# Performance work log

Hardware: AMD Instinct MI355X
Metric: run time of the kernel (lower is better)

## Reference

```python
"""Hybrid parallel-branch trunk for a flow-matching generator over latent tokens.

Inputs: x (BATCH, SEQ, D_MODEL) latent tokens on a GRID_W-wide grid (row = t // GRID_W, col = t % GRID_W);
c (BATCH, D_MODEL) per-sample conditioning; ctx (BATCH, CTX_LEN, D_MODEL) un-noised context prefix tokens;
c_ctx (D_MODEL,) learned context modulation vector; per-layer weights stacked on a leading DEPTH axis.
Each layer: adaLN-modulated sandwich-normed parallel mixer block (bidirectional RWKV-7, bidirectional gated
DeltaNet, bidirectional GLA, windowed GQA with sinks; branches merged by per-channel sigmoid gates),
then an adaLN-modulated sandwich-normed SwiGLU. Output: latent stream (BATCH, SEQ, D_MODEL).
"""
import math
import jax, jax.numpy as jnp
from jax import lax

D_MODEL = 1024
BATCH = 8
SEQ = 4096
DEPTH = 2

CTX_LEN = 256
GRID_W = 64
F32 = jnp.float32
NORM_EPS = 1e-6

N_BRANCH = 4
BRANCH_W = D_MODEL // N_BRANCH

A_HD = 64
A_HEADS = BRANCH_W // A_HD
A_W = A_HEADS * A_HD
A_DECAY_R = 32
A_AAA_R = 32
A_GATE_R = 64
A_GN_EPS = 64e-5
A_COLS = (A_W, A_W, A_W, A_DECAY_R, A_DECAY_R, A_AAA_R, A_AAA_R, A_GATE_R)
A_IN = sum(A_COLS)

B_DK = 64
B_DV = 64
B_HEADS = BRANCH_W // B_DV
B_QK = B_HEADS * B_DK
B_VW = B_HEADS * B_DV
B_CONV = 7
B_CHUNK = 64
B_COLS = (B_QK, B_QK, B_VW, B_HEADS, B_HEADS, B_HEADS, B_HEADS, B_VW)
B_IN = sum(B_COLS)

C_DV = 64
C_HEADS = BRANCH_W // C_DV
C_DK = C_DV // 2
C_QK = C_HEADS * C_DK
C_VW = C_HEADS * C_DV
C_GATE_R = 16
C_GATE_NORM = 16.0
C_CHUNK = 64
C_COLS = (C_QK, C_QK, C_VW, C_GATE_R, C_GATE_R, C_VW)
C_IN = sum(C_COLS)

D_HD = 64
D_HEADS = BRANCH_W // D_HD
D_KV_HEADS = 2
WINDOW = 128
BLOCK = 128
ROPE_BASE = 10000.0
D_COLS = (D_HEADS * D_HD, D_KV_HEADS * D_HD, D_KV_HEADS * D_HD)
D_IN = sum(D_COLS)

MIXER_COLS = (A_IN, B_IN, C_IN, D_IN, N_BRANCH * D_MODEL)
IN_WIDTH = sum(MIXER_COLS)
FFN_HIDDEN = ((8 * D_MODEL + 3 * 256 - 1) // (3 * 256)) * 256


def _split(t, sizes):
    cuts, acc = [], 0
    for s in sizes[:-1]:
        acc += s
        cuts.append(acc)
    return jnp.split(t, cuts, axis=-1)


def _rms(x, g, eps=NORM_EPS):
    xf = x.astype(F32)
    y = xf * lax.rsqrt(jnp.mean(xf * xf, axis=-1, keepdims=True) + eps)
    return y * g.astype(F32)


def _l2norm(x):
    return x * lax.rsqrt(jnp.sum(x * x, axis=-1, keepdims=True) + 1e-6)


def _centred_shift(x):
    xp = jnp.pad(x, ((0, 0), (1, 1), (0, 0)))
    return 0.5 * (xp[:, :-2] + xp[:, 2:])


def _centred_dwconv(x, w):
    k = w.shape[0]
    return lax.conv_general_dilated(x, w[:, None, :].astype(x.dtype), window_strides=(1,),
                                    padding=[(k // 2, k // 2)], dimension_numbers=('NWC', 'WIO', 'NWC'),
                                    feature_group_count=x.shape[-1])


def _to_chunks(t, c):
    b, n = t.shape[:2]
    return jnp.swapaxes(t.reshape(b, n // c, c, *t.shape[2:]), 2, 3)


def _from_chunks(t):
    t = jnp.swapaxes(t, 2, 3)
    return t.reshape(t.shape[0], -1, *t.shape[3:])


def _dir_fn(d):
    return (lambda t: jnp.flip(t, axis=1)) if d == 1 else (lambda t: t)


def _rwkv7_inputs(p, mu, w0, w2, a0, a2, g2, k_k, k_a):
    b, t, _ = p.shape
    xm = p + (_centred_shift(p) - p) * mu
    r, k, v, xwf, xwb, xaf, xab, xg = _split(xm, A_COLS)
    hd = lambda z: z.reshape(b, t, A_HEADS, A_HD)
    gate = jax.nn.sigmoid(xg) @ g2
    kk = _l2norm(hd(k * k_k))
    dirs = []
    for d, (xw, xa) in enumerate(((xwf, xaf), (xwb, xab))):
        w_raw = w0[d] + jnp.tanh(xw) @ w2[d]
        decay = jnp.exp(-jnp.exp(-jax.nn.softplus(-w_raw) - 0.5))
        a = jax.nn.sigmoid(a0[d] + xa @ a2[d])
        kd = k * (1.0 + (a - 1.0) * k_a)
        dirs.append((hd(decay), hd(kd), hd(a)))
    return hd(r), hd(v), kk, gate, dirs


def _rwkv7_scan(inputs, d, s0, reverse):
    r, v, kk, _, dirs = inputs
    decay, kd, a = dirs[d]

    def step(s, inp):
        r_t, w_t, k_t, v_t, kk_t, a_t = inp
        sa = jnp.einsum('bhvk,bhk->bhv', s, kk_t)
        s = (s * w_t[:, :, None, :] - sa[..., None] * (kk_t * a_t)[:, :, None, :]
             + v_t[..., None] * k_t[:, :, None, :])
        return s, jnp.einsum('bhvk,bhk->bhv', s, r_t)

    xs = tuple(jnp.moveaxis(z, 1, 0) for z in (r, decay, kd, v, kk, a))
    s, y = lax.scan(step, s0, xs, reverse=reverse)
    return s, jnp.moveaxis(y, 0, 1)


def _rwkv7_output(y, inputs, r_k, ln_g, ln_b):
    r, v, _, gate, dirs = inputs
    b, t = y.shape[:2]
    mean = jnp.mean(y, axis=-1, keepdims=True)
    var = jnp.mean(jnp.square(y - mean), axis=-1, keepdims=True)
    yn = ((y - mean) * lax.rsqrt(var + A_GN_EPS)).reshape(b, t, A_W) * ln_g + ln_b
    bonus = sum(jnp.sum(r * kd * r_k, axis=-1, keepdims=True) * v for (_, kd, _) in dirs)
    return (yn + bonus.reshape(b, t, A_W)) * gate


def _rwkv7_mixer(pa, ca, mu, w0, w2, a0, a2, g2, k_k, k_a, r_k, ln_g, ln_b, with_ctx):
    lat = _rwkv7_inputs(pa, mu, w0, w2, a0, a2, g2, k_k, k_a)
    ctx = _rwkv7_inputs(ca, mu, w0, w2, a0, a2, g2, k_k, k_a)
    y_lat, y_ctx = 0.0, 0.0
    for d in range(2):
        s0 = jnp.zeros((pa.shape[0], A_HEADS, A_HD, A_HD), F32)
        s_c, yc = _rwkv7_scan(ctx, d, s0, d == 1)
        _, yl = _rwkv7_scan(lat, d, s_c, d == 1)
        y_lat, y_ctx = y_lat + yl, y_ctx + yc
    out = _rwkv7_output(y_lat, lat, r_k, ln_g, ln_b)
    out_c = _rwkv7_output(y_ctx, ctx, r_k, ln_g, ln_b) if with_ctx else None
    return out, out_c


def _gdn_inputs(p, conv_w, a_log, dt_bias):
    b, t, _ = p.shape
    q, k, v, bf, bb, af, ab, g = _split(p, B_COLS)
    qkv = jax.nn.silu(_centred_dwconv(jnp.concatenate([q, k, v], axis=-1), conv_w))
    q, k, v = _split(qkv, (B_QK, B_QK, B_VW))
    q = _l2norm(q.reshape(b, t, B_HEADS, B_DK)) * (B_DK ** -0.5)
    k = _l2norm(k.reshape(b, t, B_HEADS, B_DK))
    v = v.reshape(b, t, B_HEADS, B_DV)
    dirs = []
    for d, (bx, ax) in enumerate(((bf, af), (bb, ab))):
        beta = jax.nn.sigmoid(bx)
        log_decay = -jnp.exp(a_log[d]) * jax.nn.softplus(ax + dt_bias[d])
        dirs.append((beta, log_decay))
    return q, k, v, g, dirs


def _gdn_chunked(q, k, v, beta, g, s0):
    c = B_CHUNK
    q, k, v = _to_chunks(q, c), _to_chunks(k, c), _to_chunks(v, c)
    beta, g = _to_chunks(beta, c), _to_chunks(g, c)
    gc = jnp.cumsum(g, axis=-1)
    causal = jnp.tril(jnp.ones((c, c), bool))
    strict = jnp.tril(jnp.ones((c, c), bool), -1)
    decay = jnp.exp(jnp.where(causal, gc[..., :, None] - gc[..., None, :], -jnp.inf))
    lmat = jnp.where(strict, beta[..., :, None] * jnp.einsum('bnhid,bnhjd->bnhij', k, k) * decay, 0.0)
    m = lmat + jnp.eye(c, dtype=F32)
    u = lax.linalg.triangular_solve(m, v * beta[..., None], left_side=True, lower=True, unit_diagonal=True)
    w = lax.linalg.triangular_solve(m, k * (beta * jnp.exp(gc))[..., None], left_side=True, lower=True,
                                    unit_diagonal=True)
    attn = jnp.einsum('bnhid,bnhjd->bnhij', q, k) * decay
    q_in = q * jnp.exp(gc)[..., None]
    k_st = k * jnp.exp(gc[..., -1:] - gc)[..., None]
    dec_last = jnp.exp(gc[..., -1])

    def step(s, inp):
        qi, ki, ui, wi, ai, di = inp
        v_new = ui - jnp.einsum('bhcd,bhde->bhce', wi, s)
        o = jnp.einsum('bhcd,bhde->bhce', qi, s) + jnp.einsum('bhij,bhje->bhie', ai, v_new)
        s = s * di[..., None, None] + jnp.einsum('bhcd,bhce->bhde', ki, v_new)
        return s, o

    xs = tuple(jnp.moveaxis(z, 1, 0) for z in (q_in, k_st, u, w, attn, dec_last))
    s, o = lax.scan(step, s0, xs)
    return s, _from_chunks(jnp.moveaxis(o, 0, 1))


def _gdn_mixer(pb, cb, conv_w, a_log, dt_bias, norm_g, with_ctx):
    lat = _gdn_inputs(pb, conv_w, a_log, dt_bias)
    ctx = _gdn_inputs(cb, conv_w, a_log, dt_bias)
    y_lat, y_ctx = 0.0, 0.0
    for d in range(2):
        f = _dir_fn(d)
        s0 = jnp.zeros((pb.shape[0], B_HEADS, B_DK, B_DV), F32)
        s_c, oc = _gdn_chunked(f(ctx[0]), f(ctx[1]), f(ctx[2]), f(ctx[4][d][0]), f(ctx[4][d][1]), s0)
        _, ol = _gdn_chunked(f(lat[0]), f(lat[1]), f(lat[2]), f(lat[4][d][0]), f(lat[4][d][1]), s_c)
        y_lat, y_ctx = y_lat + f(ol), y_ctx + f(oc)

    def finish(y, gate):
        b, t = y.shape[:2]
        return (_rms(y, norm_g) * jax.nn.silu(gate.reshape(b, t, B_HEADS, B_DV))).reshape(b, t, B_VW)

    return finish(y_lat, lat[3]), (finish(y_ctx, ctx[3]) if with_ctx else None)


def _gla_inputs(p, gw2, gb):
    b, t, _ = p.shape
    q, k, v, gf, gbk, g = _split(p, C_COLS)
    q = q.reshape(b, t, C_HEADS, C_DK) * (C_DK ** -0.5)
    k = k.reshape(b, t, C_HEADS, C_DK)
    v = v.reshape(b, t, C_HEADS, C_DV)
    logg = [(jax.nn.log_sigmoid(xg @ gw2[d] + gb[d]) / C_GATE_NORM).reshape(b, t, C_HEADS, C_DK)
            for d, xg in enumerate((gf, gbk))]
    return q, k, v, g, logg


def _gla_chunked(q, k, v, lg, s0):
    c = C_CHUNK
    q, k, v, lg = (_to_chunks(z, c) for z in (q, k, v, lg))
    bcum = jnp.cumsum(lg, axis=3)
    ref = bcum[:, :, :, c // 2:c // 2 + 1]
    causal = jnp.tril(jnp.ones((c, c), bool))
    a = jnp.einsum('bnhid,bnhjd->bnhij', q * jnp.exp(bcum - ref), k * jnp.exp(ref - bcum))
    o_intra = jnp.einsum('bnhij,bnhje->bnhie', jnp.where(causal, a, 0.0), v)
    b_last = bcum[:, :, :, -1:]
    q_in = q * jnp.exp(bcum)
    k_st = k * jnp.exp(b_last - bcum)
    dec_last = jnp.exp(b_last[:, :, :, 0])

    def step(s, inp):
        qi, ki, vi, di = inp
        o = jnp.einsum('bhcd,bhde->bhce', qi, s)
        s = s * di[..., None] + jnp.einsum('bhcd,bhce->bhde', ki, vi)
        return s, o

    xs = tuple(jnp.moveaxis(z, 1, 0) for z in (q_in, k_st, v, dec_last))
    s, o_inter = lax.scan(step, s0, xs)
    return s, _from_chunks(o_intra + jnp.moveaxis(o_inter, 0, 1))


def _gla_mixer(pc, cc, gw2, gb, norm_g, with_ctx):
    lat = _gla_inputs(pc, gw2, gb)
    ctx = _gla_inputs(cc, gw2, gb)
    y_lat, y_ctx = 0.0, 0.0
    for d in range(2):
        f = _dir_fn(d)
        s0 = jnp.zeros((pc.shape[0], C_HEADS, C_DK, C_DV), F32)
        s_c, oc = _gla_chunked(f(ctx[0]), f(ctx[1]), f(ctx[2]), f(ctx[4][d]), s0)
        _, ol = _gla_chunked(f(lat[0]), f(lat[1]), f(lat[2]), f(lat[4][d]), s_c)
        y_lat, y_ctx = y_lat + f(ol), y_ctx + f(oc)

    def finish(y, gate):
        b, t = y.shape[:2]
        return (_rms(y, norm_g) * jax.nn.silu(gate.reshape(b, t, C_HEADS, C_DV))).reshape(b, t, C_VW)

    return finish(y_lat, lat[3]), (finish(y_ctx, ctx[3]) if with_ctx else None)


def _axial_rope(x, rows, cols):
    half = x.shape[-1] // 2
    quarter = half // 2
    inv = ROPE_BASE ** (-jnp.arange(quarter, dtype=F32) / quarter)

    def rot(xa, pos):
        ang = pos[:, None] * inv[None, :]
        cos, sin = jnp.cos(ang)[None, :, None, :], jnp.sin(ang)[None, :, None, :]
        x1, x2 = xa[..., :quarter], xa[..., quarter:]
        return jnp.concatenate([x1 * cos - x2 * sin, x1 * sin + x2 * cos], axis=-1)

    return jnp.concatenate([rot(x[..., :half], rows), rot(x[..., half:], cols)], axis=-1)


def _window_attention(q, k, v, kc, vc, sink):
    b, s, h, hd = q.shape
    nb, grp, lc = s // BLOCK, h // D_KV_HEADS, kc.shape[1]
    scale = hd ** -0.5
    qb = q.reshape(b, nb, BLOCK, D_KV_HEADS, grp, hd)

    def band(t):
        tp = jnp.pad(t, ((0, 0), (BLOCK, BLOCK), (0, 0), (0, 0)))
        return jnp.concatenate([tp[:, o:o + s].reshape(b, nb, BLOCK, D_KV_HEADS, hd)
                                for o in (0, BLOCK, 2 * BLOCK)], axis=2)

    kb, vb = band(k), band(v)
    qpos = jnp.arange(s).reshape(nb, BLOCK)
    kpos = (jnp.arange(nb) * BLOCK - BLOCK)[:, None] + jnp.arange(3 * BLOCK)[None, :]
    valid = ((jnp.abs(qpos[:, :, None] - kpos[:, None, :]) <= WINDOW)
             & (kpos >= 0)[:, None, :] & (kpos < s)[:, None, :])
    s_loc = jnp.einsum('bnqhgd,bnkhd->bnhgqk', qb, kb) * scale
    s_loc = jnp.where(valid[None, :, None, None], s_loc, -jnp.inf)
    s_ctx = jnp.einsum('bnqhgd,bkhd->bnhgqk', qb, kc) * scale
    sink_col = jnp.broadcast_to(sink.reshape(D_KV_HEADS, grp)[:, :, None, None], s_ctx.shape[:-1] + (1,))
    prob = jax.nn.softmax(jnp.concatenate([s_ctx, s_loc, sink_col], axis=-1), axis=-1)
    o = (jnp.einsum('bnhgqk,bkhd->bnqhgd', prob[..., :lc], vc)
         + jnp.einsum('bnhgqk,bnkhd->bnqhgd', prob[..., lc:lc + 3 * BLOCK], vb))
    return o.reshape(b, s, h * hd)


def _context_attention(qc, kc, vc, sink):
    b, lc, h, hd = qc.shape
    grp = h // D_KV_HEADS
    qg = qc.reshape(b, lc, D_KV_HEADS, grp, hd)
    sc = jnp.einsum('bqhgd,bkhd->bhgqk', qg, kc) * (hd ** -0.5)
    sink_col = jnp.broadcast_to(sink.reshape(D_KV_HEADS, grp)[:, :, None, None], sc.shape[:-1] + (1,))
    prob = jax.nn.softmax(jnp.concatenate([sc, sink_col], axis=-1), axis=-1)
    return jnp.einsum('bhgqk,bkhd->bqhgd', prob[..., :lc], vc).reshape(b, lc, h * hd)


def _attn_mixer(pd, cd, sink, rows, cols, with_ctx):
    def heads(p):
        b, t, _ = p.shape
        q, k, v = _split(p, D_COLS)
        return (q.reshape(b, t, D_HEADS, D_HD), k.reshape(b, t, D_KV_HEADS, D_HD),
                v.reshape(b, t, D_KV_HEADS, D_HD))

    q, k, v = heads(pd)
    qc, kc, vc = heads(cd)
    q, k = _axial_rope(q, rows, cols), _axial_rope(k, rows, cols)
    sink = sink.astype(F32)
    y = _window_attention(q, k, v, kc, vc, sink)
    yc = _context_attention(qc, kc, vc, sink) if with_ctx else None
    return y, yc


def _merge(ys, gate_pre, gate_b, w_branch, w_out):
    acc = 0.0
    for i, y in enumerate(ys):
        g = jax.nn.sigmoid(gate_pre[..., i * D_MODEL:(i + 1) * D_MODEL] + gate_b[i])
        acc = acc + g * (y @ w_branch[i])
    return acc @ w_out


def _mixer_block(h, hc, w_in, gate_b, w_branch, w_out,
                 rwkv_mu, rwkv_w0, rwkv_w2, rwkv_a0, rwkv_a2, rwkv_g2, rwkv_kk, rwkv_ka, rwkv_rk,
                 rwkv_ln_g, rwkv_ln_b, gdn_conv, gdn_a_log, gdn_dt_bias, gdn_norm_g,
                 gla_gw2, gla_gb, gla_norm_g, attn_sink, rows, cols, with_ctx):
    p = (h @ w_in).astype(F32)
    pc = (hc @ w_in).astype(F32)
    pa, pb, pg, pd, gl = _split(p, MIXER_COLS)
    ca, cb, cg, cd, gcx = _split(pc, MIXER_COLS)
    ya, yac = _rwkv7_mixer(pa, ca, rwkv_mu, rwkv_w0, rwkv_w2, rwkv_a0, rwkv_a2, rwkv_g2, rwkv_kk, rwkv_ka,
                           rwkv_rk, rwkv_ln_g, rwkv_ln_b, with_ctx)
    yb, ybc = _gdn_mixer(pb, cb, gdn_conv, gdn_a_log, gdn_dt_bias, gdn_norm_g, with_ctx)
    yg, ygc = _gla_mixer(pg, cg, gla_gw2, gla_gb, gla_norm_g, with_ctx)
    yd, ydc = _attn_mixer(pd, cd, attn_sink, rows, cols, with_ctx)
    out = _merge((ya, yb, yg, yd), gl, gate_b, w_branch, w_out)
    out_c = _merge((yac, ybc, ygc, ydc), gcx, gate_b, w_branch, w_out) if with_ctx else None
    return out, out_c


def _swiglu(h, w1, w2):
    gt, up = jnp.split(h @ w1, 2, axis=-1)
    return (jax.nn.silu(gt) * up) @ w2


def setup_inputs(seed: int = 0) -> dict:
    key = jax.random.key(seed)
    ks = iter(jax.random.split(key, 48))
    nrm = lambda shape, s: jax.random.normal(next(ks), shape, F32) * s
    L = DEPTH
    dt = jnp.exp(jax.random.uniform(next(ks), (L, 2, B_HEADS), F32, math.log(1e-3), math.log(1e-1)))
    return {
        'x': nrm((BATCH, SEQ, D_MODEL), 1.0),
        'c': nrm((BATCH, D_MODEL), 1.0),
        'ctx': nrm((BATCH, CTX_LEN, D_MODEL), 1.0),
        'c_ctx': nrm((D_MODEL,), 1.0),
        'ada_w': nrm((L, D_MODEL, 6 * D_MODEL), 0.5 * D_MODEL ** -0.5),
        'ada_b': nrm((L, 6 * D_MODEL), 0.01),
        'norm_g': 1.0 + nrm((L, 4, D_MODEL), 0.02),
        'w_in': nrm((L, D_MODEL, IN_WIDTH), D_MODEL ** -0.5),
        'gate_b': nrm((L, N_BRANCH, D_MODEL), 0.01),
        'w_branch': nrm((L, N_BRANCH, BRANCH_W, D_MODEL), BRANCH_W ** -0.5),
        'w_out': nrm((L, D_MODEL, D_MODEL), D_MODEL ** -0.5),
        'rwkv_mu': jax.random.uniform(next(ks), (L, A_IN), F32),
        'rwkv_w0': nrm((L, 2, A_W), 0.5),
        'rwkv_w2': nrm((L, 2, A_DECAY_R, A_W), A_DECAY_R ** -0.5),
        'rwkv_a0': nrm((L, 2, A_W), 0.5),
        'rwkv_a2': nrm((L, 2, A_AAA_R, A_W), A_AAA_R ** -0.5),
        'rwkv_g2': nrm((L, A_GATE_R, A_W), A_GATE_R ** -0.5),
        'rwkv_kk': 0.85 + nrm((L, A_W), 0.05),
        'rwkv_ka': 1.0 + nrm((L, A_W), 0.05),
        'rwkv_rk': nrm((L, A_HEADS, A_HD), 0.1),
        'rwkv_ln_g': 1.0 + nrm((L, A_W), 0.02),
        'rwkv_ln_b': nrm((L, A_W), 0.01),
        'gdn_conv': nrm((L, B_CONV, 2 * B_QK + B_VW), B_CONV ** -0.5),
        'gdn_a_log': jnp.log(jax.random.uniform(next(ks), (L, 2, B_HEADS), F32, 1.0, 16.0)),
        'gdn_dt_bias': dt + jnp.log(-jnp.expm1(-dt)),
        'gdn_norm_g': 1.0 + nrm((L, B_DV), 0.02),
        'gla_gw2': nrm((L, 2, C_GATE_R, C_QK), C_GATE_R ** -0.5),
        'gla_gb': nrm((L, 2, C_QK), 0.1),
        'gla_norm_g': 1.0 + nrm((L, C_DV), 0.02),
        'attn_sink': nrm((L, D_HEADS), 0.5),
        'ffn_w1': nrm((L, D_MODEL, 2 * FFN_HIDDEN), D_MODEL ** -0.5),
        'ffn_w2': nrm((L, FFN_HIDDEN, D_MODEL), FFN_HIDDEN ** -0.5),
    }


def reference(x, c, ctx, c_ctx, ada_w, ada_b, norm_g, w_in, gate_b, w_branch, w_out,
              rwkv_mu, rwkv_w0, rwkv_w2, rwkv_a0, rwkv_a2, rwkv_g2, rwkv_kk, rwkv_ka, rwkv_rk,
              rwkv_ln_g, rwkv_ln_b, gdn_conv, gdn_a_log, gdn_dt_bias, gdn_norm_g,
              gla_gw2, gla_gb, gla_norm_g, attn_sink, ffn_w1, ffn_w2):
    n_rows = x.shape[1] // GRID_W
    rows = jnp.repeat(jnp.arange(n_rows, dtype=F32), GRID_W)
    cols = jnp.tile(jnp.arange(GRID_W, dtype=F32), n_rows)
    xc = ctx
    for l in range(DEPTH):
        last = l == DEPTH - 1
        mod = (jax.nn.silu(c) @ ada_w[l] + ada_b[l])[:, None, :]
        mod_c = (jax.nn.silu(c_ctx) @ ada_w[l] + ada_b[l])[None, None, :]
        sh1, sc1, g1, sh2, sc2, g2 = jnp.split(mod, 6, axis=-1)
        csh1, csc1, cg1, csh2, csc2, cg2 = jnp.split(mod_c, 6, axis=-1)
        ng = norm_g[l]
        h = (_rms(x, ng[0]) * (1.0 + sc1) + sh1).astype(x.dtype)
        hc = (_rms(xc, ng[0]) * (1.0 + csc1) + csh1).astype(xc.dtype)
        y, yc = _mixer_block(h, hc, w_in[l], gate_b[l], w_branch[l], w_out[l],
                             rwkv_mu[l], rwkv_w0[l], rwkv_w2[l], rwkv_a0[l], rwkv_a2[l], rwkv_g2[l],
                             rwkv_kk[l], rwkv_ka[l], rwkv_rk[l], rwkv_ln_g[l], rwkv_ln_b[l],
                             gdn_conv[l], gdn_a_log[l], gdn_dt_bias[l], gdn_norm_g[l],
                             gla_gw2[l], gla_gb[l], gla_norm_g[l], attn_sink[l], rows, cols, not last)
        x = x + (g1 * _rms(y, ng[1])).astype(x.dtype)
        h = (_rms(x, ng[2]) * (1.0 + sc2) + sh2).astype(x.dtype)
        x = x + (g2 * _rms(_swiglu(h, ffn_w1[l], ffn_w2[l]), ng[3])).astype(x.dtype)
        if not last:
            xc = xc + (cg1 * _rms(yc, ng[1])).astype(xc.dtype)
            hc = (_rms(xc, ng[2]) * (1.0 + csc2) + csh2).astype(xc.dtype)
            xc = xc + (cg2 * _rms(_swiglu(hc, ffn_w1[l], ffn_w2[l]), ng[3])).astype(xc.dtype)
    return x
```

## Files before the change

kernel.hip:

```cpp
#include <hip/hip_runtime.h>
#include <hip/hip_cooperative_groups.h>
#include <cstdio>
namespace cg = cooperative_groups;

typedef unsigned short u16;
using bf16x8 = __attribute__((ext_vector_type(8))) short;
using f32x4 = __attribute__((ext_vector_type(4))) float;

#define DM 1024
#define NBATCH 8
#define SEQ 4096
#define LC 256
#define TPB 4352
#define NROWS 34816
#define PST 3328
#define YST 1792
#define FH 2816
#define INW 7408
#define NTHR 512
#define PA 0
#define PB 960
#define PC 2000
#define PD 2800
#define NPHASE 21

struct Params {
  const float *x, *c, *ctx, *c_ctx, *ada_w, *ada_b, *norm_g, *w_in, *gate_b, *w_branch, *w_out,
      *rwkv_mu, *rwkv_w0, *rwkv_w2, *rwkv_a0, *rwkv_a2, *rwkv_g2, *rwkv_kk, *rwkv_ka, *rwkv_rk, *rwkv_ln_g,
      *rwkv_ln_b, *gdn_conv, *gdn_a_log, *gdn_dt_bias, *gdn_norm_g, *gla_gw2, *gla_gb, *gla_norm_g, *attn_sink,
      *ffn_w1, *ffn_w2;
  float* out;
  unsigned char* ws;
};

constexpr size_t SZ_WL = 36700160;
constexpr size_t OW_IN = 0;
constexpr size_t OW_G = OW_IN + (size_t)PST * 1024 * 2;
constexpr size_t OW_B = OW_G + (size_t)4096 * 1024 * 2;
constexpr size_t OW_O = OW_B + (size_t)4 * 1024 * 256 * 2;
constexpr size_t OW_1 = OW_O + (size_t)1024 * 1024 * 2;
constexpr size_t OW_2 = OW_1 + (size_t)5632 * 1024 * 2;
static_assert(OW_2 + (size_t)1024 * FH * 2 == SZ_WL, "weights size");
constexpr size_t SZ_ACT = (size_t)NROWS * DM * 2;
constexpr size_t OFF_W = 0;
constexpr size_t OFF_XC = OFF_W + 2 * SZ_WL;
constexpr size_t OFF_MODP = OFF_XC + (size_t)NBATCH * LC * DM * 4;
constexpr size_t OFF_MOD = OFF_MODP + (size_t)2 * 8 * 9 * 6144 * 4;
constexpr size_t OFF_BC = OFF_MOD + (size_t)2 * 9 * 6144 * 4;
constexpr size_t OFF_H = OFF_BC + (size_t)NROWS * 8 * 4;
constexpr size_t OFF_YS = OFF_H + SZ_ACT;
constexpr size_t OFF_BIG = OFF_YS + (size_t)NROWS * YST * 2;
constexpr size_t WS_END = OFF_BIG + (size_t)NROWS * PST * 2;
static_assert(WS_END <= (size_t)536870912, "ws too large");

__device__ __forceinline__ int launder_tid() { int t = threadIdx.x; asm volatile("" : "+v"(t)); return t; }
#define TIDX (launder_tid())
__device__ __forceinline__ u16 f2bf(float f) {
  unsigned u = __float_as_uint(f);
  u += 0x7fffu + ((u >> 16) & 1u);
  return (u16)(u >> 16);
}
__device__ __forceinline__ float bf2f(u16 h) { return __uint_as_float(((unsigned)h) << 16); }
__device__ __forceinline__ unsigned pack2(float a, float b) { return (unsigned)f2bf(a) | ((unsigned)f2bf(b) << 16); }
__device__ __forceinline__ float sigm(float x) { return 1.f / (1.f + __expf(-x)); }
__device__ __forceinline__ float siluf(float x) { return x / (1.f + __expf(-x)); }
__device__ __forceinline__ float softplusf(float x) { return fmaxf(x, 0.f) + log1pf(__expf(-fabsf(x))); }
__device__ __forceinline__ float wsum(float v) {
#pragma unroll
  for (int o = 32; o > 0; o >>= 1) v += __shfl_xor(v, o);
  return v;
}
template <int CTRL>
__device__ __forceinline__ float dppf(float x) {
  return __int_as_float(__builtin_amdgcn_update_dpp(0, __float_as_int(x), CTRL, 0xf, 0xf, false));
}
__device__ __forceinline__ float red8(float x) {
  x += dppf<0xB1>(x);
  x += dppf<0x4E>(x);
  x += dppf<0x141>(x);
  return x;
}
__device__ __forceinline__ const float* xin_row(const Params& p, int r) {
  int b = r / TPB, t = r - b * TPB;
  return t < LC ? p.ctx + ((size_t)(b * LC + t)) * DM : p.x + ((size_t)(b * SEQ + t - LC)) * DM;
}
__device__ __forceinline__ float* x_row(const Params& p, int r) {
  int b = r / TPB, t = r - b * TPB;
  return t < LC ? (float*)(p.ws + OFF_XC) + ((size_t)(b * LC + t)) * DM : p.out + ((size_t)(b * SEQ + t - LC)) * DM;
}
__device__ __forceinline__ int mod_row(int r) {
  int b = r / TPB, t = r - b * TPB;
  return t < LC ? 8 : b;
}

struct MapId { int lim, off; __device__ int operator()(int n) const { return n < lim ? n + off : -1; } };
struct MapW1 { __device__ int operator()(int n) const { int q = n >> 5, s = n & 31; return s < 16 ? q * 16 + s : FH + q * 16 + (s - 16); } };

template <class Map>
__device__ __forceinline__ void conv_tile(const float* __restrict__ src, int ld, u16* __restrict__ dst, int K, int n0,
                                          int k0, Map map, float* tile) {
  const int tid = TIDX;
  const int nn = tid & 63, kr = tid >> 6;
  const int sc = map(n0 + nn);
#pragma unroll
  for (int ps = 0; ps < 8; ps++) {
    int kk = ps * 8 + kr;
    float v = sc >= 0 ? src[(size_t)(k0 + kk) * ld + sc] : 0.f;
    tile[kk * 65 + nn] = v;
  }
  __syncthreads();
  const int n2 = tid >> 3, kc = tid & 7;
  uint4 o;
  o.x = pack2(tile[(kc * 8 + 0) * 65 + n2], tile[(kc * 8 + 1) * 65 + n2]);
  o.y = pack2(tile[(kc * 8 + 2) * 65 + n2], tile[(kc * 8 + 3) * 65 + n2]);
  o.z = pack2(tile[(kc * 8 + 4) * 65 + n2], tile[(kc * 8 + 5) * 65 + n2]);
  o.w = pack2(tile[(kc * 8 + 6) * 65 + n2], tile[(kc * 8 + 7) * 65 + n2]);
  *(uint4*)(dst + (size_t)(n0 + n2) * K + k0 + kc * 8) = o;
  __syncthreads();
}

__device__ __forceinline__ void phase_init0(const Params& p, float* sm) {
  const int tid = TIDX;
  constexpr int NMOD = 192, NCONV = 4480 * 2;
  for (int it = blockIdx.x; it < NMOD + NCONV; it += gridDim.x) {
    if (it < NMOD) {
      int l = it / 96, rem = it - l * 96, cc = rem >> 3, ks = rem & 7;
      for (int i = tid; i < 9 * 128; i += NTHR) {
        int r = i >> 7, k = i & 127;
        float v = r < 8 ? p.c[r * DM + ks * 128 + k] : p.c_ctx[ks * 128 + k];
        sm[i] = siluf(v);
      }
      __syncthreads();
      const int n = cc * 512 + tid;
      const float* w = p.ada_w + ((size_t)l * DM + ks * 128) * 6144 + n;
      float acc[9];
#pragma unroll
      for (int r = 0; r < 9; r++) acc[r] = 0.f;
#pragma unroll 4
      for (int k = 0; k < 128; k++) {
        float wv = w[(size_t)k * 6144];
#pragma unroll
        for (int r = 0; r < 9; r++) acc[r] += sm[r * 128 + k] * wv;
      }
      float* mp = (float*)(p.ws + OFF_MODP) + ((size_t)(l * 8 + ks) * 9) * 6144 + n;
#pragma unroll
      for (int r = 0; r < 9; r++) mp[(size_t)r * 6144] = acc[r];
      __syncthreads();
    } else {
      int ci = it - NMOD;
      int l = ci / 4480, rem = ci - l * 4480;
      u16* wl = (u16*)(p.ws + OFF_W + (size_t)l * SZ_WL);
      if (rem < 832) {
        int nt = rem >> 4, kt = rem & 15;
        conv_tile(p.w_in + (size_t)l * DM * INW, INW, (u16*)((char*)wl + OW_IN), 1024, nt * 64, kt * 64, MapId{3312, 0}, sm);
      } else if (rem < 832 + 1024) {
        rem -= 832;
        int nt = rem >> 4, kt = rem & 15;
        conv_tile(p.w_in + (size_t)l * DM * INW, INW, (u16*)((char*)wl + OW_G), 1024, nt * 64, kt * 64, MapId{4096, 3312}, sm);
      } else if (rem < 1856 + 256) {
        rem -= 1856;
        int br = rem >> 6, r2 = rem & 63, nt = r2 >> 2, kt = r2 & 3;
        conv_tile(p.w_branch + ((size_t)(l * 4 + br)) * 256 * DM, DM, (u16*)((char*)wl + OW_B) + (size_t)br * 1024 * 256, 256,
                  nt * 64, kt * 64, MapId{1024, 0}, sm);
      } else if (rem < 2112 + 256) {
        rem -= 2112;
        int nt = rem >> 4, kt = rem & 15;
        conv_tile(p.w_out + (size_t)l * DM * DM, DM, (u16*)((char*)wl + OW_O), 1024, nt * 64, kt * 64, MapId{1024, 0}, sm);
      } else if (rem < 2368 + 1408) {
        rem -= 2368;
        int nt = rem >> 4, kt = rem & 15;
        conv_tile(p.ffn_w1 + (size_t)l * DM * 5632, 5632, (u16*)((char*)wl + OW_1), 1024, nt * 64, kt * 64, MapW1{}, sm);
      } else {
        rem -= 3776;
        int nt = rem / 44, kt = rem - nt * 44;
        conv_tile(p.ffn_w2 + (size_t)l * FH * DM, DM, (u16*)((char*)wl + OW_2), FH, nt * 64, kt * 64, MapId{1024, 0}, sm);
      }
    }
  }
}

__device__ __forceinline__ void phase_init1(const Params& p) {
  const float* mp = (const float*)(p.ws + OFF_MODP);
  float* mo = (float*)(p.ws + OFF_MOD);
  for (int i = blockIdx.x * NTHR + TIDX; i < 2 * 9 * 6144; i += gridDim.x * NTHR) {
    int l = i / (9 * 6144), rem = i - l * 9 * 6144, r = rem / 6144, n = rem - r * 6144;
    float s = p.ada_b[l * 6144 + n];
#pragma unroll
    for (int ks = 0; ks < 8; ks++) s += mp[((size_t)((l * 8 + ks) * 9 + r)) * 6144 + n];
    mo[i] = s;
  }
}

__device__ __forceinline__ void rowpass(const Params& p, int l, int mode) {
  const int lane = TIDX & 63, wv = TIDX >> 6;
  const float* MOD = (const float*)(p.ws + OFF_MOD);
  u16* H = (u16*)(p.ws + OFF_H);
  for (int r = blockIdx.x * 8 + wv; r < NROWS; r += gridDim.x * 8) {
    const int mr = mod_row(r);
    const float* modl = MOD + ((size_t)(l * 9 + mr)) * 6144;
    float xv[16];
    if (mode == 0) {
      const float* xs = xin_row(p, r);
#pragma unroll
      for (int i = 0; i < 4; i++) {
        float4 t = *(const float4*)(xs + i * 256 + lane * 4);
        xv[i * 4 + 0] = t.x; xv[i * 4 + 1] = t.y; xv[i * 4 + 2] = t.z; xv[i * 4 + 3] = t.w;
      }
    } else {
      const u16* src = (const u16*)(p.ws + (mode == 1 ? OFF_BIG + SZ_ACT : OFF_YS)) + (size_t)r * DM;
      const float* xs = (mode == 1 && l == 0) ? xin_row(p, r) : (const float*)x_row(p, r);
      float ov[16];
      float ss = 0.f;
#pragma unroll
      for (int i = 0; i < 4; i++) {
        uint2 t = *(const uint2*)(src + i * 256 + lane * 4);
        ov[i * 4 + 0] = bf2f((u16)(t.x & 0xffff)); ov[i * 4 + 1] = bf2f((u16)(t.x >> 16));
        ov[i * 4 + 2] = bf2f((u16)(t.y & 0xffff)); ov[i * 4 + 3] = bf2f((u16)(t.y >> 16));
      }
#pragma unroll
      for (int i = 0; i < 16; i++) ss += ov[i] * ov[i];
      ss = wsum(ss);
      const float inv = rsqrtf(ss * (1.f / 1024.f) + 1e-6f);
      const float* ng = p.norm_g + (size_t)(l * 4 + (mode == 1 ? 1 : 3)) * DM;
      const float* gt = modl + (mode == 1 ? 2048 : 5120);
      float* xd = x_row(p, r);
#pragma unroll
      for (int i = 0; i < 4; i++) {
        const int col = i * 256 + lane * 4;
        float4 xo = *(const float4*)(xs + col);
        float4 g4 = *(const float4*)(gt + col);
        float4 n4 = *(const float4*)(ng + col);
        xv[i * 4 + 0] = xo.x + g4.x * (ov[i * 4 + 0] * inv * n4.x);
        xv[i * 4 + 1] = xo.y + g4.y * (ov[i * 4 + 1] * inv * n4.y);
        xv[i * 4 + 2] = xo.z + g4.z * (ov[i * 4 + 2] * inv * n4.z);
        xv[i * 4 + 3] = xo.w + g4.w * (ov[i * 4 + 3] * inv * n4.w);
        *(float4*)(xd + col) = make_float4(xv[i * 4 + 0], xv[i * 4 + 1], xv[i * 4 + 2], xv[i * 4 + 3]);
      }
    }
    int ln = l, ni = 0, sho = 0, sco = 1024;
    if (mode == 1) { ni = 2; sho = 3072; sco = 4096; }
    if (mode == 2) { if (l == 1) continue; ln = l + 1; }
    const float* modn = MOD + ((size_t)(ln * 9 + mr)) * 6144;
    const float* ng2 = p.norm_g + (size_t)(ln * 4 + ni) * DM;
    float ss2 = 0.f;
#pragma unroll
    for (int i = 0; i < 16; i++) ss2 += xv[i] * xv[i];
    ss2 = wsum(ss2);
    const float inv2 = rsqrtf(ss2 * (1.f / 1024.f) + 1e-6f);
#pragma unroll
    for (int i = 0; i < 4; i++) {
      const int col = i * 256 + lane * 4;
      float4 n4 = *(const float4*)(ng2 + col);
      float4 sc = *(const float4*)(modn + sco + col);
      float4 sh = *(const float4*)(modn + sho + col);
      float h0 = xv[i * 4 + 0] * inv2 * n4.x * (1.f + sc.x) + sh.x;
      float h1 = xv[i * 4 + 1] * inv2 * n4.y * (1.f + sc.y) + sh.y;
      float h2 = xv[i * 4 + 2] * inv2 * n4.z * (1.f + sc.z) + sh.z;
      float h3 = xv[i * 4 + 3] * inv2 * n4.w * (1.f + sc.w) + sh.w;
      uint2 o;
      o.x = pack2(h0, h1);
      o.y = pack2(h2, h3);
      *(uint2*)(H + (size_t)r * DM + col) = o;
    }
  }
}

#define LDT 72
template <int MI>
__device__ __forceinline__ void gemm_loop(const u16* __restrict__ A, int lda, const u16* __restrict__ Bt, int ldb, int K,
                                          f32x4 (&acc)[MI][4], u16* sA, u16* sB) {
  constexpr int BMT = MI * 64;
  const int tid = TIDX, lane = tid & 63, w = tid >> 6, wm = w >> 1, wn = w & 1, fr = lane & 15, fq = lane >> 4;
  uint4 ra[MI], rb[2];
  const u16* ga = A + (size_t)(tid >> 3) * lda + (tid & 7) * 8;
  const u16* gb = Bt + (size_t)(tid >> 3) * ldb + (tid & 7) * 8;
  const int so = (tid >> 3) * LDT + (tid & 7) * 8;
#pragma unroll
  for (int i = 0; i < MI; i++) ra[i] = *(const uint4*)(ga + (size_t)(i * 64) * lda);
#pragma unroll
  for (int i = 0; i < 2; i++) rb[i] = *(const uint4*)(gb + (size_t)(i * 64) * ldb);
#pragma unroll
  for (int i = 0; i < MI; i++) *(uint4*)(sA + so + i * 64 * LDT) = ra[i];
#pragma unroll
  for (int i = 0; i < 2; i++) *(uint4*)(sB + so + i * 64 * LDT) = rb[i];
  __syncthreads();
  const int nk = K >> 6;
  for (int kt = 0; kt < nk; kt++) {
    const bool more = kt + 1 < nk;
    if (more) {
#pragma unroll
      for (int i = 0; i < MI; i++) ra[i] = *(const uint4*)(ga + (size_t)(i * 64) * lda + (kt + 1) * 64);
#pragma unroll
      for (int i = 0; i < 2; i++) rb[i] = *(const uint4*)(gb + (size_t)(i * 64) * ldb + (kt + 1) * 64);
    }
    const u16* a = sA + (kt & 1) * BMT * LDT + (wm * (MI * 16) + fr) * LDT + fq * 8;
    const u16* b = sB + (kt & 1) * 128 * LDT + (wn * 64 + fr) * LDT + fq * 8;
#pragma unroll
    for (int ks = 0; ks < 2; ks++) {
      bf16x8 af[MI], bfr[4];
#pragma unroll
      for (int i = 0; i < MI; i++) af[i] = *(const bf16x8*)(a + i * 16 * LDT + ks * 32);
#pragma unroll
      for (int j = 0; j < 4; j++) bfr[j] = *(const bf16x8*)(b + j * 16 * LDT + ks * 32);
#pragma unroll
      for (int i = 0; i < MI; i++)
#pragma unroll
        for (int j = 0; j < 4; j++) acc[i][j] = __builtin_amdgcn_mfma_f32_16x16x32_bf16(af[i], bfr[j], acc[i][j], 0, 0, 0);
    }
    if (more) {
      u16* da = sA + ((kt + 1) & 1) * BMT * LDT + so;
      u16* db = sB + ((kt + 1) & 1) * 128 * LDT + so;
#pragma unroll
      for (int i = 0; i < MI; i++) *(uint4*)(da + i * 64 * LDT) = ra[i];
#pragma unroll
      for (int i = 0; i < 2; i++) *(uint4*)(db + i * 64 * LDT) = rb[i];
    }
    __syncthreads();
  }
}

template <int MI>
__device__ __forceinline__ void zero_acc(f32x4 (&acc)[MI][4]) {
#pragma unroll
  for (int i = 0; i < MI; i++)
#pragma unroll
    for (int j = 0; j < 4; j++) acc[i][j] = f32x4{0.f, 0.f, 0.f, 0.f};
}

__device__ __forceinline__ void gemm_plain(const u16* A, int lda, const u16* Bt, int K, int NT, u16* C, int ldc, unsigned char* smem) {
  u16* sA = (u16*)smem;
  u16* sB = sA + 2 * 256 * LDT;
  const int lane = TIDX & 63, w = TIDX >> 6, wm = w >> 1, wn = w & 1, fr = lane & 15, fq = lane >> 4;
  const int ntiles = (NROWS / 256) * NT;
  for (int t = blockIdx.x; t < ntiles; t += gridDim.x) {
    const int mt = t / NT, nt = t - mt * NT;
    f32x4 acc[4][4];
    zero_acc<4>(acc);
    gemm_loop<4>(A + (size_t)mt * 256 * lda, lda, Bt + (size_t)nt * 128 * K, K, K, acc, sA, sB);
    const int r0 = mt * 256 + wm * 64 + fq * 4, c0 = nt * 128 + wn * 64 + fr;
#pragma unroll
    for (int i = 0; i < 4; i++)
#pragma unroll
      for (int j = 0; j < 4; j++)
#pragma unroll
        for (int r = 0; r < 4; r++) C[(size_t)(r0 + i * 16 + r) * ldc + c0 + j * 16] = f2bf(acc[i][j][r]);
  }
}

__device__ __forceinline__ void gemm_swiglu(const u16* A, const u16* Bt, u16* C, unsigned char* smem) {
  u16* sA = (u16*)smem;
  u16* sB = sA + 2 * 256 * LDT;
  const int lane = TIDX & 63, w = TIDX >> 6, wm = w >> 1, wn = w & 1, fr = lane & 15, fq = lane >> 4;
  constexpr int NT = 44;
  const int ntiles = (NROWS / 256) * NT;
  for (int t = blockIdx.x; t < ntiles; t += gridDim.x) {
    const int mt = t / NT, nt = t - mt * NT;
    f32x4 acc[4][4];
    zero_acc<4>(acc);
    gemm_loop<4>(A + (size_t)mt * 256 * DM, DM, Bt + (size_t)nt * 128 * DM, DM, DM, acc, sA, sB);
    const int r0 = mt * 256 + wm * 64 + fq * 4, c0 = nt * 64 + wn * 32 + fr;
#pragma unroll
    for (int i = 0; i < 4; i++)
#pragma unroll
      for (int jj = 0; jj < 2; jj++)
#pragma unroll
        for (int r = 0; r < 4; r++) {
          float g = acc[i][jj * 2][r], u = acc[i][jj * 2 + 1][r];
          C[(size_t)(r0 + i * 16 + r) * FH + c0 + jj * 16] = f2bf(siluf(g) * u);
        }
  }
}

__device__ __forceinline__ void gemm_merge(const Params& p, int l, unsigned char* smem) {
  u16* sA = (u16*)smem;
  u16* sB = sA + 2 * 256 * LDT;
  const int lane = TIDX & 63, w = TIDX >> 6, wm = w >> 1, wn = w & 1, fr = lane & 15, fq = lane >> 4;
  const u16* H = (const u16*)(p.ws + OFF_H);
  const u16* Y = (const u16*)(p.ws + OFF_YS);
  const u16* Wg = (const u16*)(p.ws + OFF_W + (size_t)l * SZ_WL + OW_G);
  const u16* Wb = (const u16*)(p.ws + OFF_W + (size_t)l * SZ_WL + OW_B);
  u16* C = (u16*)(p.ws + OFF_BIG);
  constexpr int NT = 8;
  const int ntiles = (NROWS / 128) * NT;
  for (int t = blockIdx.x; t < ntiles; t += gridDim.x) {
    const int mt = t / NT, nt = t - mt * NT;
    f32x4 tot[2][4];
    zero_acc<2>(tot);
    const int c0 = nt * 128 + wn * 64 + fr;
#pragma unroll 1
    for (int br = 0; br < 4; br++) {
      f32x4 ag[2][4];
      zero_acc<2>(ag);
      gemm_loop<2>(H + (size_t)mt * 128 * DM, DM, Wg + ((size_t)br * 1024 + nt * 128) * DM, DM, DM, ag, sA, sB);
#pragma unroll
      for (int j = 0; j < 4; j++) {
        const float gb = p.gate_b[(l * 4 + br) * DM + c0 + j * 16];
#pragma unroll
        for (int i = 0; i < 2; i++)
#pragma unroll
          for (int r = 0; r < 4; r++) ag[i][j][r] = sigm(ag[i][j][r] + gb);
      }
      f32x4 ay[2][4];
      zero_acc<2>(ay);
      const int ycol = br < 3 ? br * 256 : 1536;
      gemm_loop<2>(Y + (size_t)mt * 128 * YST + ycol, YST, Wb + ((size_t)br * 1024 + nt * 128) * 256, 256, 256, ay, sA, sB);
#pragma unroll
      for (int i = 0; i < 2; i++)
#pragma unroll
        for (int j = 0; j < 4; j++)
#pragma unroll
          for (int r = 0; r < 4; r++) tot[i][j][r] += ag[i][j][r] * ay[i][j][r];
    }
    const int r0 = mt * 128 + wm * 32 + fq * 4;
#pragma unroll
    for (int i = 0; i < 2; i++)
#pragma unroll
      for (int j = 0; j < 4; j++)
#pragma unroll
        for (int r = 0; r < 4; r++) C[(size_t)(r0 + i * 16 + r) * DM + c0 + j * 16] = f2bf(tot[i][j][r]);
  }
}

#define SC_D 0
#define SC_U 2048
#define SC_P 4096
#define SC_K 6144
#define SC_DQ 8192
#define SC_YB 10240
#define SC_C1 12288
#define SC_C2 12320
#define SC_XM 12352
#define SC_W2 20544
#define SC_A2 22592
#define SC_RAW 24640

template <int MIX>
__device__ __forceinline__ void scan_item(const Params& p, int l, int b, int h, int dir, float* sm) {
  constexpr int DK = (MIX == 2) ? 32 : 64;
  constexpr int EPL = DK / 8;
  constexpr int VOFF = (MIX == 2) ? 64 : 128;
  const int tid = TIDX, lane = tid & 63, w = tid >> 6;
  const int erow = w * 8 + (lane >> 3), part = lane & 7;
  const u16* P = (const u16*)(p.ws + OFF_BIG);
  u16* YS = (u16*)(p.ws + OFF_YS);
  float* BC = (float*)(p.ws + OFF_BC);
  float* XM = sm + SC_XM;
  float s[EPL];
#pragma unroll
  for (int i = 0; i < EPL; i++) s[i] = 0.f;
  __syncthreads();
  if (MIX == 0) {
    for (int i = tid; i < 2048; i += NTHR) {
      int ii = i >> 6, n = i & 63;
      sm[SC_W2 + i] = p.rwkv_w2[((size_t)(l * 2 + dir) * 32 + ii) * 256 + h * 64 + n];
      sm[SC_A2 + i] = p.rwkv_a2[((size_t)(l * 2 + dir) * 32 + ii) * 256 + h * 64 + n];
    }
  } else if (MIX == 1) {
    for (int i = tid; i < 7 * 192; i += NTHR) {
      int ii = i / 192, c = i - ii * 192;
      int cc = (c >> 6) * 256 + h * 64 + (c & 63);
      sm[SC_W2 + i] = p.gdn_conv[((size_t)l * 7 + ii) * 768 + cc];
    }
  } else {
    for (int i = tid; i < 512; i += NTHR) {
      int ii = i >> 5, n = i & 31;
      sm[SC_W2 + i] = p.gla_gw2[((size_t)(l * 2 + dir) * 16 + ii) * 128 + h * 32 + n];
    }
  }
  __syncthreads();

  for (int ch = 0; ch < TPB / 32; ch++) {
    int seg_row0, seg_len, t_lo;
    if (ch < 8) {
      seg_row0 = b * TPB; seg_len = LC;
      t_lo = dir == 0 ? ch * 32 : (LC - 32 - ch * 32);
    } else {
      seg_row0 = b * TPB + LC; seg_len = SEQ;
      t_lo = dir == 0 ? (ch - 8) * 32 : (SEQ - 32 - (ch - 8) * 32);
    }
    const u16* Pseg = P + (size_t)seg_row0 * PST;
    if (MIX == 0) {
#pragma unroll 4
      for (int i = 0; i < 16; i++) {
        int idx = tid + i * NTHR;
        int tt = idx >> 8, c = idx & 255;
        int col = c < 64 ? h * 64 + c
                : c < 128 ? 256 + h * 64 + (c - 64)
                : c < 192 ? 512 + h * 64 + (c - 128)
                : c < 224 ? 768 + dir * 32 + (c - 192)
                          : 832 + dir * 32 + (c - 224);
        int t = t_lo + tt;
        const u16* pp = Pseg + (size_t)t * PST + PA + col;
        float pv = bf2f(pp[0]);
        float pprev = t > 0 ? bf2f(pp[-PST]) : 0.f;
        float pnext = t < seg_len - 1 ? bf2f(pp[PST]) : 0.f;
        float xm = pv + (0.5f * (pprev + pnext) - pv) * p.rwkv_mu[l * 960 + col];
        if (c >= 192 && c < 224) xm = tanhf(xm);
        XM[tt * 256 + c] = xm;
      }
    } else if (MIX == 1) {
      u16* RAW = (u16*)(sm + SC_RAW);
      for (int idx = tid; idx < 38 * 192; idx += NTHR) {
        int tr = idx / 192, c = idx - tr * 192;
        int t = t_lo - 3 + tr;
        int col = PB + (c >> 6) * 256 + h * 64 + (c & 63);
        RAW[idx] = (t >= 0 && t < seg_len) ? Pseg[(size_t)t * PST + col] : (u16)0;
      }
      if (tid < 32) {
        const u16* pp = Pseg + (size_t)(t_lo + tid) * PST + PB;
        float bx = bf2f(pp[768 + dir * 4 + h]);
        float ax = bf2f(pp[776 + dir * 4 + h]);
        float beta = sigm(bx);
        float ld = -__expf(p.gdn_a_log[(l * 2 + dir) * 4 + h]) * softplusf(ax + p.gdn_dt_bias[(l * 2 + dir) * 4 + h]);
        XM[tid * 256 + 192] = beta;
        XM[tid * 256 + 193] = __expf(ld);
      }
      __syncthreads();
      for (int idx = tid; idx < 32 * 192; idx += NTHR) {
        int tt = idx / 192, c = idx - tt * 192;
        float a = 0.f;
#pragma unroll
        for (int i = 0; i < 7; i++) a += bf2f(RAW[(tt + i) * 192 + c]) * sm[SC_W2 + i * 192 + c];
        XM[tt * 256 + c] = siluf(a);
      }
    } else {
      for (int idx = tid; idx < 32 * 144; idx += NTHR) {
        int tt = idx / 144, c = idx - tt * 144;
        int col = c < 32 ? h * 32 + c
                : c < 64 ? 128 + h * 32 + (c - 32)
                : c < 128 ? 256 + h * 64 + (c - 64)
                          : 512 + dir * 16 + (c - 128);
        float v = bf2f(Pseg[(size_t)(t_lo + tt) * PST + PC + col]);
        if (c < 32) v *= 0.17677669529663687f;
        XM[tt * 256 + c] = v;
      }
    }
    __syncthreads();
    if (MIX == 0) {
      const int n = lane, j = h * 64 + n;
      const float kkp = p.rwkv_kk[l * 256 + j], kap = p.rwkv_ka[l * 256 + j], rkp = p.rwkv_rk[l * 256 + j];
      const float w0 = p.rwkv_w0[(l * 2 + dir) * 256 + j], a0 = p.rwkv_a0[(l * 2 + dir) * 256 + j];
#pragma unroll 1
      for (int q = 0; q < 4; q++) {
        const int tt = w + q * 8;
        const float* xr = XM + tt * 256;
        float r = xr[n], k = xr[64 + n];
        float kx = k * kkp;
        float ss = wsum(kx * kx);
        float kk = kx * rsqrtf(ss + 1e-6f);
        float wr = w0, ar = a0;
#pragma unroll 8
        for (int i = 0; i < 32; i++) {
          wr += xr[192 + i] * sm[SC_W2 + i * 64 + n];
          ar += xr[224 + i] * sm[SC_A2 + i * 64 + n];
        }
        float decay = __expf(-0.6065306597126334f * sigm(wr));
        float a = sigm(ar);
        float kd = k * (1.f + (a - 1.f) * kap);
        sm[SC_D + tt * 64 + n] = decay;
        sm[SC_U + tt * 64 + n] = kk;
        sm[SC_P + tt * 64 + n] = -kk * a;
        sm[SC_K + tt * 64 + n] = kd;
        sm[SC_DQ + tt * 64 + n] = decay * r;
        float c1 = wsum(-kk * a * r), c2 = wsum(kd * r), bc = wsum(r * kd * rkp);
        if (lane == 0) {
          sm[SC_C1 + tt] = c1;
          sm[SC_C2 + tt] = c2;
          BC[(size_t)(seg_row0 + t_lo + tt) * 8 + h * 2 + dir] = bc;
        }
      }
    } else if (MIX == 1) {
      const int n = lane;
#pragma unroll 1
      for (int q = 0; q < 4; q++) {
        const int tt = w + q * 8;
        const float* xr = XM + tt * 256;
        float qv = xr[n], k = xr[64 + n];
        float sq = wsum(qv * qv), sk = wsum(k * k);
        float qn = qv * rsqrtf(sq + 1e-6f) * 0.125f;
        float kn = k * rsqrtf(sk + 1e-6f);
        float beta = xr[192], alpha = xr[193];
        sm[SC_D + tt * 64 + n] = alpha;
        sm[SC_U + tt * 64 + n] = kn;
        sm[SC_P + tt * 64 + n] = -alpha * beta * kn;
        sm[SC_K + tt * 64 + n] = beta * kn;
        sm[SC_DQ + tt * 64 + n] = alpha * qn;
        float dkq = wsum(kn * qn);
        if (lane == 0) {
          sm[SC_C1 + tt] = -alpha * beta * dkq;
          sm[SC_C2 + tt] = beta * dkq;
        }
      }
    } else {
#pragma unroll
      for (int q = 0; q < 2; q++) {
        const int idx = tid + q * NTHR;
        const int tt = idx >> 5, n = idx & 31;
        const float* xr = XM + tt * 256;
        float lg = p.gla_gb[(l * 2 + dir) * 128 + h * 32 + n];
#pragma unroll
        for (int i = 0; i < 16; i++) lg += xr[128 + i] * sm[SC_W2 + i * 32 + n];
        float ls = fminf(lg, 0.f) - log1pf(__expf(-fabsf(lg)));
        float alpha = __expf(ls * (1.f / 16.f));
        float qv = xr[n], k = xr[32 + n];
        sm[SC_D + tt * 64 + n] = alpha;
        sm[SC_K + tt * 64 + n] = k;
        sm[SC_DQ + tt * 64 + n] = alpha * qv;
        float d = k * qv;
#pragma unroll
        for (int o = 16; o > 0; o >>= 1) d += __shfl_xor(d, o);
        if (n == 0) sm[SC_C2 + tt] = d;
      }
    }
    __syncthreads();
#pragma unroll 2
    for (int st = 0; st < 32; st++) {
      const int tt = dir ? 31 - st : st;
      const int o = tt * 64 + part * EPL;
      float dv[EPL], kv[EPL], qv[EPL], uv[EPL], pv[EPL];
#pragma unroll
      for (int i = 0; i < EPL; i += 4) {
        float4 t4 = *(const float4*)(sm + SC_D + o + i);
        dv[i] = t4.x; dv[i + 1] = t4.y; dv[i + 2] = t4.z; dv[i + 3] = t4.w;
        t4 = *(const float4*)(sm + SC_K + o + i);
        kv[i] = t4.x; kv[i + 1] = t4.y; kv[i + 2] = t4.z; kv[i + 3] = t4.w;
        t4 = *(const float4*)(sm + SC_DQ + o + i);
        qv[i] = t4.x; qv[i + 1] = t4.y; qv[i + 2] = t4.z; qv[i + 3] = t4.w;
        if (MIX != 2) {
          t4 = *(const float4*)(sm + SC_U + o + i);
          uv[i] = t4.x; uv[i + 1] = t4.y; uv[i + 2] = t4.z; uv[i + 3] = t4.w;
          t4 = *(const float4*)(sm + SC_P + o + i);
          pv[i] = t4.x; pv[i + 1] = t4.y; pv[i + 2] = t4.z; pv[i + 3] = t4.w;
        }
      }
      const float vv = XM[tt * 256 + VOFF + erow];
      const float c2 = sm[SC_C2 + tt];
      float sq = 0.f, sa = 0.f;
#pragma unroll
      for (int i = 0; i < EPL; i++) sq += s[i] * qv[i];
      if (MIX != 2) {
#pragma unroll
        for (int i = 0; i < EPL; i++) sa += s[i] * uv[i];
        sa = red8(sa);
      }
      sq = red8(sq);
      float y = sq + vv * c2;
      if (MIX != 2) y += sa * sm[SC_C1 + tt];
#pragma unroll
      for (int i = 0; i < EPL; i++) {
        float t = s[i] * dv[i] + vv * kv[i];
        if (MIX != 2) t += sa * pv[i];
        s[i] = t;
      }
      if (part == 0) sm[SC_YB + tt * 64 + erow] = y;
    }
    __syncthreads();
    for (int idx = tid; idx < 2048; idx += NTHR) {
      int tt = idx >> 6, e = idx & 63;
      YS[(size_t)(seg_row0 + t_lo + tt) * YST + dir * 768 + MIX * 256 + h * 64 + e] = f2bf(sm[SC_YB + idx]);
    }
  }
}

__device__ __forceinline__ void attn_item(const Params& p, int l, int b, int qb, int hk, bool isctx, unsigned char* smem) {
  u16* KS = (u16*)smem;
  u16* VT = KS + 64 * LDT;
  u16* PL = VT + 64 * LDT;
  float2* ROPE = (float2*)(PL + 8 * 32 * LDT);
  const int tid = TIDX, lane = tid & 63, w = tid >> 6, fr = lane & 15, fq = lane >> 4;
  const u16* P = (const u16*)(p.ws + OFF_BIG);
  u16* Y = (u16*)(p.ws + OFF_YS);
  const int qh = hk * 2 + (w >> 2);
  const int tb = qb * 128 + (w & 3) * 32;
  const int qrow0 = b * TPB + (isctx ? 0 : LC);
  __syncthreads();
  for (int i = tid; i < 1024; i += NTHR) {
    int pos = i >> 4, fi = i & 15;
    float inv = powf(10000.f, -(float)fi / 16.f);
    float sn, cs;
    sincosf((float)pos * inv, &sn, &cs);
    ROPE[i] = make_float2(cs, sn);
  }
  __syncthreads();
  bf16x8 qf[2][2];
#pragma unroll
  for (int mi = 0; mi < 2; mi++)
#pragma unroll
    for (int ks = 0; ks < 2; ks++) {
      const int tq = tb + mi * 16 + fr;
      const u16* qp = P + (size_t)(qrow0 + tq) * PST + PD + qh * 64 + ks * 32;
      uint4 own = *(const uint4*)(qp + fq * 8);
      uint4 par = *(const uint4*)(qp + (fq ^ 2) * 8);
      const unsigned ow[4] = {own.x, own.y, own.z, own.w};
      const unsigned pw[4] = {par.x, par.y, par.z, par.w};
      const int pos = ks == 0 ? (tq >> 6) : (tq & 63);
      bf16x8 f;
#pragma unroll
      for (int jj = 0; jj < 8; jj++) {
        float xo = bf2f((u16)((ow[jj >> 1] >> ((jj & 1) * 16)) & 0xffff));
        float xp = bf2f((u16)((pw[jj >> 1] >> ((jj & 1) * 16)) & 0xffff));
        float v = xo;
        if (!isctx) {
          float2 cs = ROPE[pos * 16 + (fq & 1) * 8 + jj];
          v = fq < 2 ? xo * cs.x - xp * cs.y : xp * cs.y + xo * cs.x;
        }
        f[jj] = (short)f2bf(v * 0.125f);
      }
      qf[mi][ks] = f;
    }
  f32x4 oacc[2][4];
#pragma unroll
  for (int mi = 0; mi < 2; mi++)
#pragma unroll
    for (int nd = 0; nd < 4; nd++) oacc[mi][nd] = f32x4{0.f, 0.f, 0.f, 0.f};
  float mrow[2][4], lrow[2][4];
#pragma unroll
  for (int mi = 0; mi < 2; mi++)
#pragma unroll
    for (int r = 0; r < 4; r++) { mrow[mi][r] = -1e30f; lrow[mi][r] = 0.f; }

  const int q0 = qb * 128;
  const int band_lo = isctx ? 0 : max(0, q0 - 128), band_hi = isctx ? 0 : min(SEQ, q0 + 256);
  const int ntile = 4 + (band_hi - band_lo) / 64;
  u16* pl = PL + w * 32 * LDT;
  for (int tl = 0; tl < ntile; tl++) {
    const bool band = tl >= 4;
    const int k0 = band ? band_lo + (tl - 4) * 64 : tl * 64;
    __syncthreads();
    {
      const int key = tid >> 3, kc = tid & 7;
      const int kpos = k0 + key;
      const u16* kp = P + (size_t)(b * TPB + (band ? LC : 0) + kpos) * PST + PD + 256 + hk * 64;
      uint4 own = *(const uint4*)(kp + kc * 8);
      uint4 vv = *(const uint4*)(kp + 128 + kc * 8);
      if (band) {
        uint4 par = *(const uint4*)(kp + (kc ^ 2) * 8);
        const unsigned ow[4] = {own.x, own.y, own.z, own.w};
        const unsigned pw[4] = {par.x, par.y, par.z, par.w};
        const int pos = kc < 4 ? (kpos >> 6) : (kpos & 63);
        unsigned res[4];
#pragma unroll
        for (int jj = 0; jj < 8; jj += 2) {
          float v2[2];
#pragma unroll
          for (int e = 0; e < 2; e++) {
            float xo = bf2f((u16)((ow[jj >> 1] >> (e * 16)) & 0xffff));
            float xp = bf2f((u16)((pw[jj >> 1] >> (e * 16)) & 0xffff));
            float2 cs = ROPE[pos * 16 + (kc & 1) * 8 + jj + e];
            v2[e] = (kc & 2) == 0 ? xo * cs.x - xp * cs.y : xp * cs.y + xo * cs.x;
          }
          res[jj >> 1] = pack2(v2[0], v2[1]);
        }
        own = make_uint4(res[0], res[1], res[2], res[3]);
      }
      *(uint4*)(KS + key * LDT + kc * 8) = own;
      const unsigned vw[4] = {vv.x, vv.y, vv.z, vv.w};
#pragma unroll
      for (int jj = 0; jj < 8; jj++) VT[(kc * 8 + jj) * LDT + key] = (u16)((vw[jj >> 1] >> ((jj & 1) * 16)) & 0xffff);
    }
    __syncthreads();
    f32x4 sc[2][4];
#pragma unroll
    for (int mi = 0; mi < 2; mi++)
#pragma unroll
      for (int nj = 0; nj < 4; nj++) sc[mi][nj] = f32x4{0.f, 0.f, 0.f, 0.f};
#pragma unroll
    for (int ks = 0; ks < 2; ks++) {
      bf16x8 kf[4];
#pragma unroll
      for (int nj = 0; nj < 4; nj++) kf[nj] = *(const bf16x8*)(KS + (nj * 16 + fr) * LDT + ks * 32 + fq * 8);
#pragma unroll
      for (int mi = 0; mi < 2; mi++)
#pragma unroll
        for (int nj = 0; nj < 4; nj++) sc[mi][nj] = __builtin_amdgcn_mfma_f32_16x16x32_bf16(qf[mi][ks], kf[nj], sc[mi][nj], 0, 0, 0);
    }
#pragma unroll
    for (int mi = 0; mi < 2; mi++)
#pragma unroll
      for (int r = 0; r < 4; r++) {
        const int qpos = tb + mi * 16 + fq * 4 + r;
        float mx = -1e30f;
#pragma unroll
        for (int nj = 0; nj < 4; nj++) {
          float v = sc[mi][nj][r];
          if (band) {
            int d = qpos - (k0 + nj * 16 + fr);
            if (d > 128 || d < -128) v = -1e30f;
          }
          sc[mi][nj][r] = v;
          mx = fmaxf(mx, v);
        }
        mx = fmaxf(mx, __shfl_xor(mx, 1));
        mx = fmaxf(mx, __shfl_xor(mx, 2));
        mx = fmaxf(mx, __shfl_xor(mx, 4));
        mx = fmaxf(mx, __shfl_xor(mx, 8));
        const float mnew = fmaxf(mrow[mi][r], mx);
        const float alpha = __expf(mrow[mi][r] - mnew);
        mrow[mi][r] = mnew;
        float ls = 0.f;
#pragma unroll
        for (int nj = 0; nj < 4; nj++) {
          float pe = __expf(sc[mi][nj][r] - mnew);
          ls += pe;
          pl[(mi * 16 + fq * 4 + r) * LDT + nj * 16 + fr] = f2bf(pe);
        }
        lrow[mi][r] = lrow[mi][r] * alpha + ls;
#pragma unroll
        for (int nd = 0; nd < 4; nd++) oacc[mi][nd][r] *= alpha;
      }
    asm volatile("s_waitcnt lgkmcnt(0)" ::: "memory");
    __builtin_amdgcn_wave_barrier();
#pragma unroll
    for (int ks = 0; ks < 2; ks++) {
      bf16x8 pf[2], vf[4];
#pragma unroll
      for (int mi = 0; mi < 2; mi++) pf[mi] = *(const bf16x8*)(pl + (mi * 16 + fr) * LDT + ks * 32 + fq * 8);
#pragma unroll
      for (int nd = 0; nd < 4; nd++) vf[nd] = *(const bf16x8*)(VT + (nd * 16 + fr) * LDT + ks * 32 + fq * 8);
#pragma unroll
      for (int mi = 0; mi < 2; mi++)
#pragma unroll
        for (int nd = 0; nd < 4; nd++) oacc[mi][nd] = __builtin_amdgcn_mfma_f32_16x16x32_bf16(pf[mi], vf[nd], oacc[mi][nd], 0, 0, 0);
    }
    asm volatile("s_waitcnt lgkmcnt(0)" ::: "memory");
    __builtin_amdgcn_wave_barrier();
  }
  const float sink = p.attn_sink[l * 4 + qh];
#pragma unroll
  for (int mi = 0; mi < 2; mi++)
#pragma unroll
    for (int r = 0; r < 4; r++) {
      float ls = lrow[mi][r];
      ls += __shfl_xor(ls, 1);
      ls += __shfl_xor(ls, 2);
      ls += __shfl_xor(ls, 4);
      ls += __shfl_xor(ls, 8);
      ls += __expf(sink - mrow[mi][r]);
      const float inv = 1.f / ls;
      const int tq = tb + mi * 16 + fq * 4 + r;
#pragma unroll
      for (int nd = 0; nd < 4; nd++) Y[(size_t)(qrow0 + tq) * YST + 1536 + qh * 64 + nd * 16 + fr] = f2bf(oacc[mi][nd][r] * inv);
    }
}

__device__ __forceinline__ void phase_mix(const Params& p, int l, unsigned char* smem) {
  float* sm = (float*)smem;
  constexpr int NSCAN = 192, NATT = 512 + 32;
  const int G = gridDim.x;
  int nscan_blocks = G > NSCAN ? NSCAN : G;
  int natt_blocks = G > NSCAN ? G - NSCAN : G;
  int att_first = G > NSCAN ? NSCAN : 0;
  if ((int)blockIdx.x < nscan_blocks) {
    for (int it = blockIdx.x; it < NSCAN; it += nscan_blocks) {
      int mix = it / 64, rem = it & 63, b = rem >> 3, h = (rem >> 1) & 3, dir = rem & 1;
      if (mix == 0) scan_item<0>(p, l, b, h, dir, sm);
      else if (mix == 1) scan_item<1>(p, l, b, h, dir, sm);
      else scan_item<2>(p, l, b, h, dir, sm);
    }
  }
  if ((int)blockIdx.x >= att_first) {
    for (int it = blockIdx.x - att_first; it < NATT; it += natt_blocks) {
      if (it < 512) {
        int b = it >> 6, qb = (it >> 1) & 31, hk = it & 1;
        attn_item(p, l, b, qb, hk, false, smem);
      } else {
        int r = it - 512, b = r >> 2, qb = (r >> 1) & 1, hk = r & 1;
        attn_item(p, l, b, qb, hk, true, smem);
      }
    }
  }
}

__device__ __forceinline__ void phase_post(const Params& p, int l) {
  const int lane = TIDX & 63, wv = TIDX >> 6;
  const u16* P = (const u16*)(p.ws + OFF_BIG);
  u16* YS = (u16*)(p.ws + OFF_YS);
  const float* BC = (const float*)(p.ws + OFF_BC);
  const int j0 = lane * 4, hd = lane >> 4;
  for (int r = blockIdx.x * 8 + wv; r < NROWS; r += gridDim.x * 8) {
    const int b = r / TPB, t = r - b * TPB;
    const bool has_prev = (t != 0) && (t != LC), has_next = (t != LC - 1) && (t != TPB - 1);
    u16* ys = YS + (size_t)r * YST;
    const u16* pr = P + (size_t)r * PST;
    float y[3][4];
#pragma unroll
    for (int m = 0; m < 3; m++) {
      uint2 a = *(const uint2*)(ys + m * 256 + j0);
      uint2 c = *(const uint2*)(ys + 768 + m * 256 + j0);
      y[m][0] = bf2f((u16)(a.x & 0xffff)) + bf2f((u16)(c.x & 0xffff));
      y[m][1] = bf2f((u16)(a.x >> 16)) + bf2f((u16)(c.x >> 16));
      y[m][2] = bf2f((u16)(a.y & 0xffff)) + bf2f((u16)(c.y & 0xffff));
      y[m][3] = bf2f((u16)(a.y >> 16)) + bf2f((u16)(c.y >> 16));
    }
    float o[3][4];
    {
      float sum = y[0][0] + y[0][1] + y[0][2] + y[0][3];
      sum += __shfl_xor(sum, 1); sum += __shfl_xor(sum, 2); sum += __shfl_xor(sum, 4); sum += __shfl_xor(sum, 8);
      const float mean = sum * (1.f / 64.f);
      float vs = 0.f;
#pragma unroll
      for (int i = 0; i < 4; i++) { float d = y[0][i] - mean; vs += d * d; }
      vs += __shfl_xor(vs, 1); vs += __shfl_xor(vs, 2); vs += __shfl_xor(vs, 4); vs += __shfl_xor(vs, 8);
      const float rstd = rsqrtf(vs * (1.f / 64.f) + 64e-5f);
      float sg;
      {
        const int col = 896 + lane;
        float pv = bf2f(pr[PA + col]);
        float pp = has_prev ? bf2f(pr[PA + col - PST]) : 0.f;
        float pn = has_next ? bf2f(pr[PA + col + PST]) : 0.f;
        float xm = pv + (0.5f * (pp + pn) - pv) * p.rwkv_mu[l * 960 + col];
        sg = sigm(xm);
      }
      float gate[4] = {0.f, 0.f, 0.f, 0.f};
      const float* g2 = p.rwkv_g2 + (size_t)l * 64 * 256 + j0;
#pragma unroll 8
      for (int i = 0; i < 64; i++) {
        float si = __shfl(sg, i);
        float4 gw = *(const float4*)(g2 + i * 256);
        gate[0] += si * gw.x; gate[1] += si * gw.y; gate[2] += si * gw.z; gate[3] += si * gw.w;
      }
      const float bcs = BC[(size_t)r * 8 + hd * 2] + BC[(size_t)r * 8 + hd * 2 + 1];
#pragma unroll
      for (int i = 0; i < 4; i++) {
        const int col = 512 + j0 + i;
        float pv = bf2f(pr[PA + col]);
        float pp = has_prev ? bf2f(pr[PA + col - PST]) : 0.f;
        float pn = has_next ? bf2f(pr[PA + col + PST]) : 0.f;
        float v = pv + (0.5f * (pp + pn) - pv) * p.rwkv_mu[l * 960 + col];
        float yn = (y[0][i] - mean) * rstd * p.rwkv_ln_g[l * 256 + j0 + i] + p.rwkv_ln_b[l * 256 + j0 + i];
        o[0][i] = (yn + bcs * v) * gate[i];
      }
    }
#pragma unroll
    for (int m = 1; m < 3; m++) {
      float ss = y[m][0] * y[m][0] + y[m][1] * y[m][1] + y[m][2] * y[m][2] + y[m][3] * y[m][3];
      ss += __shfl_xor(ss, 1); ss += __shfl_xor(ss, 2); ss += __shfl_xor(ss, 4); ss += __shfl_xor(ss, 8);
      const float inv = rsqrtf(ss * (1.f / 64.f) + 1e-6f);
      const float* ng = (m == 1 ? p.gdn_norm_g : p.gla_norm_g) + l * 64 + (lane & 15) * 4;
      const u16* gp = pr + (m == 1 ? PB + 784 : PC + 544) + j0;
#pragma unroll
      for (int i = 0; i < 4; i++) o[m][i] = y[m][i] * inv * ng[i] * siluf(bf2f(gp[i]));
    }
    asm volatile("s_waitcnt vmcnt(0)" ::: "memory");
    __builtin_amdgcn_wave_barrier();
#pragma unroll
    for (int m = 0; m < 3; m++) {
      uint2 ov;
      ov.x = pack2(o[m][0], o[m][1]);
      ov.y = pack2(o[m][2], o[m][3]);
      *(uint2*)(ys + m * 256 + j0) = ov;
    }
  }
}

#if defined(SKIPS)
#define EN(k) (SKIPS != (k))
#elif !defined(ONLYS)
#define EN(k) 1
#else
#define EN(k) (ONLYS == (k))
#endif
__device__ __forceinline__ void run_phase(const Params& p, int ph, unsigned char* smem) {
  if (ph == 0) { if (EN(10)) phase_init0(p, (float*)smem); return; }
  if (ph == 1) { if (EN(11)) phase_init1(p); return; }
  int l = 0, s = 9;
  if (ph >= 3) { l = (ph - 3) / 9; s = (ph - 3) - l * 9; }
  unsigned char* wl = p.ws + OFF_W + (size_t)l * SZ_WL;
  if (s == 9 || s == 5 || s == 8) {
    if (EN(5)) rowpass(p, l, s == 9 ? 0 : (s == 5 ? 1 : 2));
  } else if (s == 0 || s == 4 || s == 7) {
    const u16 *A, *Bt; u16* C; int lda, K, NT, ldc;
    if (s == 0) { A = (const u16*)(p.ws + OFF_H); lda = DM; Bt = (const u16*)(wl + OW_IN); K = DM; NT = PST / 128; C = (u16*)(p.ws + OFF_BIG); ldc = PST; }
    else if (s == 4) { A = (const u16*)(p.ws + OFF_BIG); lda = DM; Bt = (const u16*)(wl + OW_O); K = DM; NT = 8; C = (u16*)(p.ws + OFF_BIG + SZ_ACT); ldc = DM; }
    else { A = (const u16*)(p.ws + OFF_BIG); lda = FH; Bt = (const u16*)(wl + OW_2); K = FH; NT = 8; C = (u16*)(p.ws + OFF_YS); ldc = DM; }
    if (EN(0)) gemm_plain(A, lda, Bt, K, NT, C, ldc, smem);
  } else if (s == 1) {
    if (EN(1)) phase_mix(p, l, smem);
  } else if (s == 2) {
    if (EN(2)) phase_post(p, l);
  } else if (s == 3) {
    if (EN(3)) gemm_merge(p, l, smem);
  } else {
    if (EN(6)) gemm_swiglu((const u16*)(p.ws + OFF_H), (const u16*)(wl + OW_1), (u16*)(p.ws + OFF_BIG), smem);
  }
}

__global__ void __launch_bounds__(NTHR) hybrid_flow_mega(Params p, int ph0, int ph1) {
  __shared__ __attribute__((aligned(16))) unsigned char smem[114688];
  cg::grid_group grid = cg::this_grid();
  for (int ph = ph0; ph < ph1; ph++) {
    run_phase(p, ph, smem);
    if (ph + 1 < ph1) grid.sync();
  }
}

extern "C" void kernel_launch(void* const* d_in, const int* in_sizes, int n_in, void* d_out, int out_size, void* d_ws,
                              size_t ws_size, hipStream_t stream) {
  Params p{};
  const float** pp = (const float**)&p;
  for (int i = 0; i < 32; i++) pp[i] = (const float*)d_in[i];
  p.out = (float*)d_out;
  p.ws = (unsigned char*)d_ws;
  static int grid_blocks = 0;
  if (!grid_blocks) {
    int dev = 0, cus = 0, per_cu = 0;
    hipGetDevice(&dev);
    hipDeviceGetAttribute(&cus, hipDeviceAttributeMultiprocessorCount, dev);
    hipOccupancyMaxActiveBlocksPerMultiprocessor(&per_cu, hybrid_flow_mega, NTHR, 0);
    if (per_cu < 1) per_cu = 1;
    grid_blocks = cus * per_cu;
  }
#ifdef MULTI_LAUNCH
  for (int ph = 0; ph < NPHASE; ph++) {
    hipLaunchKernelGGL(hybrid_flow_mega, dim3(grid_blocks), dim3(NTHR), 0, stream, p, ph, ph + 1);
  }
#else
  int ph0 = 0, ph1 = NPHASE;
  void* args[] = {&p, &ph0, &ph1};
  hipError_t e = hipLaunchCooperativeKernel((void*)hybrid_flow_mega, dim3(grid_blocks), dim3(NTHR), args, 0, stream);
  if (e != hipSuccess) fprintf(stderr, "cooperative launch failed: %s (grid %d)\n", hipGetErrorString(e), grid_blocks);
#endif
}
```

Before: 14.53 ms.

## Split scans into producer/consumer waves with MFMA projections and value-slice parallelism

Rewrites the linear-recurrence scan items so each block handles one quarter of the value dimension (rq), splitting the work fourfold into 768 items. Producer waves compute the per-chunk features, using MFMA for the low-rank decay and gate projections, into double-buffered LDS while consumer waves run the recurrence, so feature preparation overlaps the serial scan. The change also schedules all scan items before attention on every block rather than partitioning blocks between them, switches to hardware rcp and rsq intrinsics, and makes the neighbour loads in the post phase branchless. In exchange it uses more LDS and recomputes the shared feature preparation in each of the four value-slice blocks.

```diff
diff --git a/kernel.hip b/kernel.hip
--- a/kernel.hip
+++ b/kernel.hip
@@ -62,8 +62,9 @@
 }
 __device__ __forceinline__ float bf2f(u16 h) { return __uint_as_float(((unsigned)h) << 16); }
 __device__ __forceinline__ unsigned pack2(float a, float b) { return (unsigned)f2bf(a) | ((unsigned)f2bf(b) << 16); }
-__device__ __forceinline__ float sigm(float x) { return 1.f / (1.f + __expf(-x)); }
-__device__ __forceinline__ float siluf(float x) { return x / (1.f + __expf(-x)); }
+__device__ __forceinline__ float sigm(float x) { return __builtin_amdgcn_rcpf(1.f + __expf(-x)); }
+__device__ __forceinline__ float siluf(float x) { return x * __builtin_amdgcn_rcpf(1.f + __expf(-x)); }
+__device__ __forceinline__ float rsq(float x) { return __builtin_amdgcn_rsqf(x); }
 __device__ __forceinline__ float softplusf(float x) { return fmaxf(x, 0.f) + log1pf(__expf(-fabsf(x))); }
 __device__ __forceinline__ float wsum(float v) {
 #pragma unroll
@@ -220,7 +221,7 @@
 #pragma unroll
       for (int i = 0; i < 16; i++) ss += ov[i] * ov[i];
       ss = wsum(ss);
-      const float inv = rsqrtf(ss * (1.f / 1024.f) + 1e-6f);
+      const float inv = rsq(ss * (1.f / 1024.f) + 1e-6f);
       const float* ng = p.norm_g + (size_t)(l * 4 + (mode == 1 ? 1 : 3)) * DM;
       const float* gt = modl + (mode == 1 ? 2048 : 5120);
       float* xd = x_row(p, r);
@@ -246,7 +247,7 @@
 #pragma unroll
     for (int i = 0; i < 16; i++) ss2 += xv[i] * xv[i];
     ss2 = wsum(ss2);
-    const float inv2 = rsqrtf(ss2 * (1.f / 1024.f) + 1e-6f);
+    const float inv2 = rsq(ss2 * (1.f / 1024.f) + 1e-6f);
 #pragma unroll
     for (int i = 0; i < 4; i++) {
       const int col = i * 256 + lane * 4;
@@ -421,244 +422,361 @@
   }
 }
 
-#define SC_D 0
-#define SC_U 2048
-#define SC_P 4096
-#define SC_K 6144
-#define SC_DQ 8192
-#define SC_YB 10240
-#define SC_C1 12288
-#define SC_C2 12320
-#define SC_XM 12352
-#define SC_W2 20544
-#define SC_A2 22592
-#define SC_RAW 24640
+#define S2_BUF 10816
+#define S2_D 0
+#define S2_U 2048
+#define S2_P 4096
+#define S2_K 6144
+#define S2_DQ 8192
+#define S2_V 10240
+#define S2_C1 10752
+#define S2_C2 10784
+#define S2_ST (2 * S2_BUF)
+#define S2_YB (S2_ST + 8192)
+
+__device__ __forceinline__ float red16(float x) {
+  x += dppf<0xB1>(x);
+  x += dppf<0x4E>(x);
+  x += dppf<0x141>(x);
+  x += dppf<0x140>(x);
+  return x;
+}
+__device__ __forceinline__ void wave_lds_sync() {
+  asm volatile("s_waitcnt lgkmcnt(0)" ::: "memory");
+  __builtin_amdgcn_wave_barrier();
+}
 
 template <int MIX>
-__device__ __forceinline__ void scan_item(const Params& p, int l, int b, int h, int dir, float* sm) {
-  constexpr int DK = (MIX == 2) ? 32 : 64;
-  constexpr int EPL = DK / 8;
+__device__ __forceinline__ void scan2_item(const Params& p, int l, int b, int h, int dir, int rq, float* sm) {
+  constexpr int EPL = (MIX == 2) ? 2 : 4;
   constexpr int VOFF = (MIX == 2) ? 64 : 128;
-  const int tid = TIDX, lane = tid & 63, w = tid >> 6;
-  const int erow = w * 8 + (lane >> 3), part = lane & 7;
+  const int tid = TIDX, lane = tid & 63, w = tid >> 6, fr = lane & 15, fq = lane >> 4;
+  const bool producer = w >= 4;
+  const int pw = w & 3;
   const u16* P = (const u16*)(p.ws + OFF_BIG);
   u16* YS = (u16*)(p.ws + OFF_YS);
   float* BC = (float*)(p.ws + OFF_BC);
-  float* XM = sm + SC_XM;
+  float* ST = sm + S2_ST + pw * 2048;
   float s[EPL];
 #pragma unroll
   for (int i = 0; i < EPL; i++) s[i] = 0.f;
+
+  bf16x8 bw2[4], ba2[4];
+  float cst[5][4];
+  float cw[3][7];
+  float muv[4];
+  int colv[4];
+#pragma unroll
+  for (int i = 0; i < 4; i++) { bw2[i] = bf16x8{0, 0, 0, 0, 0, 0, 0, 0}; ba2[i] = bw2[i]; muv[i] = 0.f; colv[i] = 0; }
+  if (producer) {
+    if (MIX == 0) {
+#pragma unroll
+      for (int nt = 0; nt < 4; nt++) {
+        const int jch = h * 64 + nt * 16 + fr;
+#pragma unroll
+        for (int jj = 0; jj < 8; jj++) {
+          bw2[nt][jj] = (short)f2bf(p.rwkv_w2[((size_t)(l * 2 + dir) * 32 + fq * 8 + jj) * 256 + jch]);
+          ba2[nt][jj] = (short)f2bf(p.rwkv_a2[((size_t)(l * 2 + dir) * 32 + fq * 8 + jj) * 256 + jch]);
+        }
+        cst[0][nt] = p.rwkv_w0[(l * 2 + dir) * 256 + jch];
+        cst[1][nt] = p.rwkv_a0[(l * 2 + dir) * 256 + jch];
+        cst[2][nt] = p.rwkv_ka[l * 256 + jch];
+        cst[3][nt] = p.rwkv_kk[l * 256 + jch];
+        cst[4][nt] = p.rwkv_rk[l * 256 + jch];
+      }
+#pragma unroll
+      for (int i = 0; i < 4; i++) {
+        const int c = lane + 64 * i;
+        colv[i] = i < 3 ? i * 256 + h * 64 + lane : (lane < 32 ? 768 + dir * 32 + lane : 832 + dir * 32 + (lane - 32));
+        muv[i] = p.rwkv_mu[l * 960 + colv[i]];
+        (void)c;
+      }
+    } else if (MIX == 1) {
+#pragma unroll
+      for (int i = 0; i < 3; i++) {
+        colv[i] = PB + i * 256 + h * 64 + lane;
+#pragma unroll
+        for (int tp = 0; tp < 7; tp++) cw[i][tp] = p.gdn_conv[((size_t)l * 7 + tp) * 768 + i * 256 + h * 64 + lane];
+      }
+    } else {
+#pragma unroll
+      for (int nt = 0; nt < 2; nt++) {
+#pragma unroll
+        for (int jj = 0; jj < 8; jj++)
+          bw2[nt][jj] = fq < 2 ? (short)f2bf(p.gla_gw2[((size_t)(l * 2 + dir) * 16 + fq * 8 + jj) * 128 + h * 32 + nt * 16 + fr]) : (short)0;
+        cst[0][nt] = p.gla_gb[(l * 2 + dir) * 128 + h * 32 + nt * 16 + fr];
+      }
+      colv[0] = PC + h * 32 + lane;
+      if (lane >= 32) colv[0] = PC + 128 + h * 32 + (lane - 32);
+      colv[1] = PC + 256 + h * 64 + lane;
+      colv[2] = PC + 512 + dir * 16 + (lane & 15);
+    }
+  }
   __syncthreads();
-  if (MIX == 0) {
-    for (int i = tid; i < 2048; i += NTHR) {
-      int ii = i >> 6, n = i & 63;
-      sm[SC_W2 + i] = p.rwkv_w2[((size_t)(l * 2 + dir) * 32 + ii) * 256 + h * 64 + n];
-      sm[SC_A2 + i] = p.rwkv_a2[((size_t)(l * 2 + dir) * 32 + ii) * 256 + h * 64 + n];
-    }
-  } else if (MIX == 1) {
-    for (int i = tid; i < 7 * 192; i += NTHR) {
-      int ii = i / 192, c = i - ii * 192;
-      int cc = (c >> 6) * 256 + h * 64 + (c & 63);
-      sm[SC_W2 + i] = p.gdn_conv[((size_t)l * 7 + ii) * 768 + cc];
-    }
-  } else {
-    for (int i = tid; i < 512; i += NTHR) {
-      int ii = i >> 5, n = i & 31;
-      sm[SC_W2 + i] = p.gla_gw2[((size_t)(l * 2 + dir) * 16 + ii) * 128 + h * 32 + n];
-    }
-  }
-  __syncthreads();
-
-  for (int ch = 0; ch < TPB / 32; ch++) {
-    int seg_row0, seg_len, t_lo;
-    if (ch < 8) {
-      seg_row0 = b * TPB; seg_len = LC;
-      t_lo = dir == 0 ? ch * 32 : (LC - 32 - ch * 32);
-    } else {
-      seg_row0 = b * TPB + LC; seg_len = SEQ;
-      t_lo = dir == 0 ? (ch - 8) * 32 : (SEQ - 32 - (ch - 8) * 32);
-    }
-    const u16* Pseg = P + (size_t)seg_row0 * PST;
-    if (MIX == 0) {
+
+  for (int c = 0; c <= TPB / 32 + 1; c++) {
+    if (producer) {
+      if (c >= 2) {
+        const int cc = c - 2;
+        int seg_row0, t_lo;
+        if (cc < 8) { seg_row0 = b * TPB; t_lo = dir == 0 ? cc * 32 : (LC - 32 - cc * 32); }
+        else { seg_row0 = b * TPB + LC; t_lo = dir == 0 ? (cc - 8) * 32 : (SEQ - 32 - (cc - 8) * 32); }
+        const float* yb = sm + S2_YB + (cc & 1) * 512;
+        const int t2 = tid - 256;
+#pragma unroll
+        for (int i = 0; i < 2; i++) {
+          const int idx = t2 + i * 256, tt = idx >> 4, e = idx & 15;
+          YS[(size_t)(seg_row0 + t_lo + tt) * YST + dir * 768 + MIX * 256 + h * 64 + rq * 16 + e] = f2bf(yb[idx]);
+        }
+      }
+      if (c < TPB / 32) {
+        int seg_row0, seg_len, t_lo;
+        if (c < 8) { seg_row0 = b * TPB; seg_len = LC; t_lo = dir == 0 ? c * 32 : (LC - 32 - c * 32); }
+        else { seg_row0 = b * TPB + LC; seg_len = SEQ; t_lo = dir == 0 ? (c - 8) * 32 : (SEQ - 32 - (c - 8) * 32); }
+        const u16* Pseg = P + (size_t)seg_row0 * PST;
+        float* B = sm + (c & 1) * S2_BUF;
+        const int t0 = t_lo + pw * 8;
+        if (MIX == 0) {
+          float raw[10][4];
+#pragma unroll
+          for (int rr = 0; rr < 10; rr++) {
+            const int t = t0 - 1 + rr;
+            const float okf = (t >= 0 && t < seg_len) ? 1.f : 0.f;
+            const int tc = min(max(t, 0), seg_len - 1);
+#pragma unroll
+            for (int i = 0; i < 4; i++) raw[rr][i] = bf2f(Pseg[(size_t)tc * PST + PA + colv[i]]) * okf;
+          }
+#pragma unroll
+          for (int j = 0; j < 8; j++)
+#pragma unroll
+            for (int i = 0; i < 4; i++) {
+              float xm = raw[j + 1][i] + (0.5f * (raw[j][i] + raw[j + 2][i]) - raw[j + 1][i]) * muv[i];
+              if (i == 3 && lane < 32) xm = tanhf(xm);
+              ST[j * 256 + lane + 64 * i] = xm;
+            }
+        } else if (MIX == 1) {
+          float raw[14][3];
+#pragma unroll
+          for (int rr = 0; rr < 14; rr++) {
+            const int t = t0 - 3 + rr;
+            const float okf = (t >= 0 && t < seg_len) ? 1.f : 0.f;
+            const int tc = min(max(t, 0), seg_len - 1);
+#pragma unroll
+            for (int i = 0; i < 3; i++) raw[rr][i] = bf2f(Pseg[(size_t)tc * PST + colv[i]]) * okf;
+          }
+#pragma unroll
+          for (int j = 0; j < 8; j++)
+#pragma unroll
+            for (int i = 0; i < 3; i++) {
+              float a = 0.f;
+#pragma unroll
+              for (int tp = 0; tp < 7; tp++) a += raw[j + tp][i] * cw[i][tp];
+              ST[j * 256 + lane + 64 * i] = siluf(a);
+            }
+          if (lane < 8) {
+            const u16* pp = Pseg + (size_t)(t0 + lane) * PST + PB;
+            float bx = bf2f(pp[768 + dir * 4 + h]);
+            float ax = bf2f(pp[776 + dir * 4 + h]);
+            float ld = -__expf(p.gdn_a_log[(l * 2 + dir) * 4 + h]) * softplusf(ax + p.gdn_dt_bias[(l * 2 + dir) * 4 + h]);
+            ST[lane * 256 + 192] = sigm(bx);
+            ST[lane * 256 + 193] = __expf(ld);
+          }
+        } else {
+          u16 raw[8][3];
+#pragma unroll
+          for (int j = 0; j < 8; j++) {
+            const u16* pp = Pseg + (size_t)(t0 + j) * PST;
+#pragma unroll
+            for (int i = 0; i < 3; i++) raw[j][i] = pp[colv[i]];
+          }
+          const float qs = lane < 32 ? 0.17677669529663687f : 1.f;
+#pragma unroll
+          for (int j = 0; j < 8; j++) {
+            ST[j * 256 + lane] = bf2f(raw[j][0]) * qs;
+            ST[j * 256 + 64 + lane] = bf2f(raw[j][1]);
+            if (lane < 16) ST[j * 256 + 128 + lane] = bf2f(raw[j][2]);
+          }
+        }
+        wave_lds_sync();
+        const bool vl = fq < 2;
+        if (MIX == 0) {
+          bf16x8 aw, aa;
+#pragma unroll
+          for (int jj = 0; jj < 8; jj++) {
+            aw[jj] = fr < 8 ? (short)f2bf(ST[fr * 256 + 192 + fq * 8 + jj]) : (short)0;
+            aa[jj] = fr < 8 ? (short)f2bf(ST[fr * 256 + 224 + fq * 8 + jj]) : (short)0;
+          }
+          f32x4 accw[4], acca[4];
+#pragma unroll
+          for (int nt = 0; nt < 4; nt++) {
+            accw[nt] = __builtin_amdgcn_mfma_f32_16x16x32_bf16(aw, bw2[nt], f32x4{0.f, 0.f, 0.f, 0.f}, 0, 0, 0);
+            acca[nt] = __builtin_amdgcn_mfma_f32_16x16x32_bf16(aa, ba2[nt], f32x4{0.f, 0.f, 0.f, 0.f}, 0, 0, 0);
+          }
+#pragma unroll
+          for (int r = 0; r < 4; r++) {
+            const int j = (fq & 1) * 4 + r, tt = pw * 8 + j;
+            float kkx[4], av[4], kdv[4], rv[4], dec[4];
+            float ss = 0.f;
+#pragma unroll
+            for (int nt = 0; nt < 4; nt++) {
+              const int n = nt * 16 + fr;
+              rv[nt] = ST[j * 256 + n];
+              const float kx = ST[j * 256 + 64 + n];
+              dec[nt] = __expf(-0.6065306597126334f * sigm(cst[0][nt] + accw[nt][r]));
+              av[nt] = sigm(cst[1][nt] + acca[nt][r]);
+              kdv[nt] = kx * (1.f + (av[nt] - 1.f) * cst[2][nt]);
+              kkx[nt] = kx * cst[3][nt];
+              ss += kkx[nt] * kkx[nt];
+            }
+            ss = red16(ss);
+            const float rs = rsq(ss + 1e-6f);
+            float c1 = 0.f, c2 = 0.f, bc = 0.f;
+#pragma unroll
+            for (int nt = 0; nt < 4; nt++) {
+              const int n = nt * 16 + fr;
+              const float kk = kkx[nt] * rs;
+              if (vl) {
+                B[S2_D + tt * 64 + n] = dec[nt];
+                B[S2_U + tt * 64 + n] = kk;
+                B[S2_P + tt * 64 + n] = -kk * av[nt];
+                B[S2_K + tt * 64 + n] = kdv[nt];
+                B[S2_DQ + tt * 64 + n] = dec[nt] * rv[nt];
+              }
+              c1 += -kk * av[nt] * rv[nt];
+              c2 += kdv[nt] * rv[nt];
+              bc += rv[nt] * kdv[nt] * cst[4][nt];
+            }
+            c1 = red16(c1); c2 = red16(c2); bc = red16(bc);
+            if (vl && fr == 0) {
+              B[S2_C1 + tt] = c1;
+              B[S2_C2 + tt] = c2;
+              if (rq == 0) BC[(size_t)(seg_row0 + t_lo + tt) * 8 + h * 2 + dir] = bc;
+            }
+          }
+        } else if (MIX == 1) {
+#pragma unroll
+          for (int r = 0; r < 4; r++) {
+            const int j = (fq & 1) * 4 + r, tt = pw * 8 + j;
+            float qv[4], kv[4];
+            float sq = 0.f, sk = 0.f;
+#pragma unroll
+            for (int nt = 0; nt < 4; nt++) {
+              const int n = nt * 16 + fr;
+              qv[nt] = ST[j * 256 + n];
+              kv[nt] = ST[j * 256 + 64 + n];
+              sq += qv[nt] * qv[nt];
+              sk += kv[nt] * kv[nt];
+            }
+            sq = red16(sq); sk = red16(sk);
+            const float rq_ = rsq(sq + 1e-6f) * 0.125f, rk_ = rsq(sk + 1e-6f);
+            const float beta = ST[j * 256 + 192], alpha = ST[j * 256 + 193];
+            float dkq = 0.f;
+#pragma unroll
+            for (int nt = 0; nt < 4; nt++) {
+              const int n = nt * 16 + fr;
+              const float qn = qv[nt] * rq_, kn = kv[nt] * rk_;
+              if (vl) {
+                B[S2_D + tt * 64 + n] = alpha;
+                B[S2_U + tt * 64 + n] = kn;
+                B[S2_P + tt * 64 + n] = -alpha * beta * kn;
+                B[S2_K + tt * 64 + n] = beta * kn;
+                B[S2_DQ + tt * 64 + n] = alpha * qn;
+              }
+              dkq += kn * qn;
+            }
+            dkq = red16(dkq);
+            if (vl && fr == 0) {
+              B[S2_C1 + tt] = -alpha * beta * dkq;
+              B[S2_C2 + tt] = beta * dkq;
+            }
+          }
+        } else {
+          bf16x8 ag;
+#pragma unroll
+          for (int jj = 0; jj < 8; jj++) ag[jj] = (fr < 8 && fq < 2) ? (short)f2bf(ST[fr * 256 + 128 + fq * 8 + jj]) : (short)0;
+          f32x4 accg[2];
+#pragma unroll
+          for (int nt = 0; nt < 2; nt++) accg[nt] = __builtin_amdgcn_mfma_f32_16x16x32_bf16(ag, bw2[nt], f32x4{0.f, 0.f, 0.f, 0.f}, 0, 0, 0);
+#pragma unroll
+          for (int r = 0; r < 4; r++) {
+            const int j = (fq & 1) * 4 + r, tt = pw * 8 + j;
+            float dkq = 0.f;
+#pragma unroll
+            for (int nt = 0; nt < 2; nt++) {
+              const int n = nt * 16 + fr;
+              const float lg = cst[0][nt] + accg[nt][r];
+              const float ls = fminf(lg, 0.f) - log1pf(__expf(-fabsf(lg)));
+              const float alpha = __expf(ls * (1.f / 16.f));
+              const float qv = ST[j * 256 + n], kv = ST[j * 256 + 32 + n];
+              if (vl) {
+                B[S2_D + tt * 64 + n] = alpha;
+                B[S2_K + tt * 64 + n] = kv;
+                B[S2_DQ + tt * 64 + n] = alpha * qv;
+              }
+              dkq += kv * qv;
+            }
+            dkq = red16(dkq);
+            if (vl && fr == 0) B[S2_C2 + tt] = dkq;
+          }
+        }
+#pragma unroll
+        for (int i = 0; i < 2; i++) {
+          const int idx = lane + 64 * i, j = idx >> 4, e = idx & 15;
+          B[S2_V + (pw * 8 + j) * 16 + e] = ST[j * 256 + VOFF + rq * 16 + e];
+        }
+      }
+    } else if (c >= 1 && c <= TPB / 32) {
+      const float* B = sm + ((c - 1) & 1) * S2_BUF;
+      float* yb = sm + S2_YB + ((c - 1) & 1) * 512;
+      const int rl = w * 4 + fq;
 #pragma unroll 4
-      for (int i = 0; i < 16; i++) {
-        int idx = tid + i * NTHR;
-        int tt = idx >> 8, c = idx & 255;
-        int col = c < 64 ? h * 64 + c
-                : c < 128 ? 256 + h * 64 + (c - 64)
-                : c < 192 ? 512 + h * 64 + (c - 128)
-                : c < 224 ? 768 + dir * 32 + (c - 192)
-                          : 832 + dir * 32 + (c - 224);
-        int t = t_lo + tt;
-        const u16* pp = Pseg + (size_t)t * PST + PA + col;
-        float pv = bf2f(pp[0]);
-        float pprev = t > 0 ? bf2f(pp[-PST]) : 0.f;
-        float pnext = t < seg_len - 1 ? bf2f(pp[PST]) : 0.f;
-        float xm = pv + (0.5f * (pprev + pnext) - pv) * p.rwkv_mu[l * 960 + col];
-        if (c >= 192 && c < 224) xm = tanhf(xm);
-        XM[tt * 256 + c] = xm;
-      }
-    } else if (MIX == 1) {
-      u16* RAW = (u16*)(sm + SC_RAW);
-      for (int idx = tid; idx < 38 * 192; idx += NTHR) {
-        int tr = idx / 192, c = idx - tr * 192;
-        int t = t_lo - 3 + tr;
-        int col = PB + (c >> 6) * 256 + h * 64 + (c & 63);
-        RAW[idx] = (t >= 0 && t < seg_len) ? Pseg[(size_t)t * PST + col] : (u16)0;
-      }
-      if (tid < 32) {
-        const u16* pp = Pseg + (size_t)(t_lo + tid) * PST + PB;
-        float bx = bf2f(pp[768 + dir * 4 + h]);
-        float ax = bf2f(pp[776 + dir * 4 + h]);
-        float beta = sigm(bx);
-        float ld = -__expf(p.gdn_a_log[(l * 2 + dir) * 4 + h]) * softplusf(ax + p.gdn_dt_bias[(l * 2 + dir) * 4 + h]);
-        XM[tid * 256 + 192] = beta;
-        XM[tid * 256 + 193] = __expf(ld);
-      }
-      __syncthreads();
-      for (int idx = tid; idx < 32 * 192; idx += NTHR) {
-        int tt = idx / 192, c = idx - tt * 192;
-        float a = 0.f;
-#pragma unroll
-        for (int i = 0; i < 7; i++) a += bf2f(RAW[(tt + i) * 192 + c]) * sm[SC_W2 + i * 192 + c];
-        XM[tt * 256 + c] = siluf(a);
-      }
-    } else {
-      for (int idx = tid; idx < 32 * 144; idx += NTHR) {
-        int tt = idx / 144, c = idx - tt * 144;
-        int col = c < 32 ? h * 32 + c
-                : c < 64 ? 128 + h * 32 + (c - 32)
-                : c < 128 ? 256 + h * 64 + (c - 64)
-                          : 512 + dir * 16 + (c - 128);
-        float v = bf2f(Pseg[(size_t)(t_lo + tt) * PST + PC + col]);
-        if (c < 32) v *= 0.17677669529663687f;
-        XM[tt * 256 + c] = v;
+      for (int st = 0; st < 32; st++) {
+        const int tt = dir ? 31 - st : st;
+        const int o = tt * 64 + fr * EPL;
+        float dv[EPL], kv[EPL], qv[EPL], uv[EPL], pv[EPL];
+        if (EPL == 4) {
+          float4 t4 = *(const float4*)(B + S2_D + o);
+          dv[0] = t4.x; dv[1] = t4.y; dv[2] = t4.z; dv[3] = t4.w;
+          t4 = *(const float4*)(B + S2_K + o);
+          kv[0] = t4.x; kv[1] = t4.y; kv[2] = t4.z; kv[3] = t4.w;
+          t4 = *(const float4*)(B + S2_DQ + o);
+          qv[0] = t4.x; qv[1] = t4.y; qv[2] = t4.z; qv[3] = t4.w;
+          t4 = *(const float4*)(B + S2_U + o);
+          uv[0] = t4.x; uv[1] = t4.y; uv[2] = t4.z; uv[3] = t4.w;
+          t4 = *(const float4*)(B + S2_P + o);
+          pv[0] = t4.x; pv[1] = t4.y; pv[2] = t4.z; pv[3] = t4.w;
+        } else {
+          float2 t2 = *(const float2*)(B + S2_D + o);
+          dv[0] = t2.x; dv[1] = t2.y;
+          t2 = *(const float2*)(B + S2_K + o);
+          kv[0] = t2.x; kv[1] = t2.y;
+          t2 = *(const float2*)(B + S2_DQ + o);
+          qv[0] = t2.x; qv[1] = t2.y;
+          uv[0] = uv[1] = pv[0] = pv[1] = 0.f;
+        }
+        const float vv = B[S2_V + tt * 16 + rl];
+        const float c2 = B[S2_C2 + tt];
+        float sq = 0.f, sa = 0.f;
+#pragma unroll
+        for (int i = 0; i < EPL; i++) sq += s[i] * qv[i];
+        if (MIX != 2) {
+#pragma unroll
+          for (int i = 0; i < EPL; i++) sa += s[i] * uv[i];
+          sa = red16(sa);
+        }
+        sq = red16(sq);
+        float y = sq + vv * c2;
+        if (MIX != 2) y += sa * B[S2_C1 + tt];
+#pragma unroll
+        for (int i = 0; i < EPL; i++) {
+          float t = s[i] * dv[i] + vv * kv[i];
+          if (MIX != 2) t += sa * pv[i];
+          s[i] = t;
+        }
+        yb[tt * 16 + rl] = y;
       }
     }
     __syncthreads();
-    if (MIX == 0) {
-      const int n = lane, j = h * 64 + n;
-      const float kkp = p.rwkv_kk[l * 256 + j], kap = p.rwkv_ka[l * 256 + j], rkp = p.rwkv_rk[l * 256 + j];
-      const float w0 = p.rwkv_w0[(l * 2 + dir) * 256 + j], a0 = p.rwkv_a0[(l * 2 + dir) * 256 + j];
-#pragma unroll 1
-      for (int q = 0; q < 4; q++) {
-        const int tt = w + q * 8;
-        const float* xr = XM + tt * 256;
-        float r = xr[n], k = xr[64 + n];
-        float kx = k * kkp;
-        float ss = wsum(kx * kx);
-        float kk = kx * rsqrtf(ss + 1e-6f);
-        float wr = w0, ar = a0;
-#pragma unroll 8
-        for (int i = 0; i < 32; i++) {
-          wr += xr[192 + i] * sm[SC_W2 + i * 64 + n];
-          ar += xr[224 + i] * sm[SC_A2 + i * 64 + n];
-        }
-        float decay = __expf(-0.6065306597126334f * sigm(wr));
-        float a = sigm(ar);
-        float kd = k * (1.f + (a - 1.f) * kap);
-        sm[SC_D + tt * 64 + n] = decay;
-        sm[SC_U + tt * 64 + n] = kk;
-        sm[SC_P + tt * 64 + n] = -kk * a;
-        sm[SC_K + tt * 64 + n] = kd;
-        sm[SC_DQ + tt * 64 + n] = decay * r;
-        float c1 = wsum(-kk * a * r), c2 = wsum(kd * r), bc = wsum(r * kd * rkp);
-        if (lane == 0) {
-          sm[SC_C1 + tt] = c1;
-          sm[SC_C2 + tt] = c2;
-          BC[(size_t)(seg_row0 + t_lo + tt) * 8 + h * 2 + dir] = bc;
-        }
-      }
-    } else if (MIX == 1) {
-      const int n = lane;
-#pragma unroll 1
-      for (int q = 0; q < 4; q++) {
-        const int tt = w + q * 8;
-        const float* xr = XM + tt * 256;
-        float qv = xr[n], k = xr[64 + n];
-        float sq = wsum(qv * qv), sk = wsum(k * k);
-        float qn = qv * rsqrtf(sq + 1e-6f) * 0.125f;
-        float kn = k * rsqrtf(sk + 1e-6f);
-        float beta = xr[192], alpha = xr[193];
-        sm[SC_D + tt * 64 + n] = alpha;
-        sm[SC_U + tt * 64 + n] = kn;
-        sm[SC_P + tt * 64 + n] = -alpha * beta * kn;
-        sm[SC_K + tt * 64 + n] = beta * kn;
-        sm[SC_DQ + tt * 64 + n] = alpha * qn;
-        float dkq = wsum(kn * qn);
-        if (lane == 0) {
-          sm[SC_C1 + tt] = -alpha * beta * dkq;
-          sm[SC_C2 + tt] = beta * dkq;
-        }
-      }
-    } else {
-#pragma unroll
-      for (int q = 0; q < 2; q++) {
-        const int idx = tid + q * NTHR;
-        const int tt = idx >> 5, n = idx & 31;
-        const float* xr = XM + tt * 256;
-        float lg = p.gla_gb[(l * 2 + dir) * 128 + h * 32 + n];
-#pragma unroll
-        for (int i = 0; i < 16; i++) lg += xr[128 + i] * sm[SC_W2 + i * 32 + n];
-        float ls = fminf(lg, 0.f) - log1pf(__expf(-fabsf(lg)));
-        float alpha = __expf(ls * (1.f / 16.f));
-        float qv = xr[n], k = xr[32 + n];
-        sm[SC_D + tt * 64 + n] = alpha;
-        sm[SC_K + tt * 64 + n] = k;
-        sm[SC_DQ + tt * 64 + n] = alpha * qv;
-        float d = k * qv;
-#pragma unroll
-        for (int o = 16; o > 0; o >>= 1) d += __shfl_xor(d, o);
-        if (n == 0) sm[SC_C2 + tt] = d;
-      }
-    }
-    __syncthreads();
-#pragma unroll 2
-    for (int st = 0; st < 32; st++) {
-      const int tt = dir ? 31 - st : st;
-      const int o = tt * 64 + part * EPL;
-      float dv[EPL], kv[EPL], qv[EPL], uv[EPL], pv[EPL];
-#pragma unroll
-      for (int i = 0; i < EPL; i += 4) {
-        float4 t4 = *(const float4*)(sm + SC_D + o + i);
-        dv[i] = t4.x; dv[i + 1] = t4.y; dv[i + 2] = t4.z; dv[i + 3] = t4.w;
-        t4 = *(const float4*)(sm + SC_K + o + i);
-        kv[i] = t4.x; kv[i + 1] = t4.y; kv[i + 2] = t4.z; kv[i + 3] = t4.w;
-        t4 = *(const float4*)(sm + SC_DQ + o + i);
-        qv[i] = t4.x; qv[i + 1] = t4.y; qv[i + 2] = t4.z; qv[i + 3] = t4.w;
-        if (MIX != 2) {
-          t4 = *(const float4*)(sm + SC_U + o + i);
-          uv[i] = t4.x; uv[i + 1] = t4.y; uv[i + 2] = t4.z; uv[i + 3] = t4.w;
-          t4 = *(const float4*)(sm + SC_P + o + i);
-          pv[i] = t4.x; pv[i + 1] = t4.y; pv[i + 2] = t4.z; pv[i + 3] = t4.w;
-        }
-      }
-      const float vv = XM[tt * 256 + VOFF + erow];
-      const float c2 = sm[SC_C2 + tt];
-      float sq = 0.f, sa = 0.f;
-#pragma unroll
-      for (int i = 0; i < EPL; i++) sq += s[i] * qv[i];
-      if (MIX != 2) {
-#pragma unroll
-        for (int i = 0; i < EPL; i++) sa += s[i] * uv[i];
-        sa = red8(sa);
-      }
-      sq = red8(sq);
-      float y = sq + vv * c2;
-      if (MIX != 2) y += sa * sm[SC_C1 + tt];
-#pragma unroll
-      for (int i = 0; i < EPL; i++) {
-        float t = s[i] * dv[i] + vv * kv[i];
-        if (MIX != 2) t += sa * pv[i];
-        s[i] = t;
-      }
-      if (part == 0) sm[SC_YB + tt * 64 + erow] = y;
-    }
-    __syncthreads();
-    for (int idx = tid; idx < 2048; idx += NTHR) {
-      int tt = idx >> 6, e = idx & 63;
-      YS[(size_t)(seg_row0 + t_lo + tt) * YST + dir * 768 + MIX * 256 + h * 64 + e] = f2bf(sm[SC_YB + idx]);
-    }
   }
 }
 
@@ -733,8 +851,8 @@
       const u16* kp = P + (size_t)(b * TPB + (band ? LC : 0) + kpos) * PST + PD + 256 + hk * 64;
       uint4 own = *(const uint4*)(kp + kc * 8);
       uint4 vv = *(const uint4*)(kp + 128 + kc * 8);
+      uint4 par = *(const uint4*)(kp + (kc ^ 2) * 8);
       if (band) {
-        uint4 par = *(const uint4*)(kp + (kc ^ 2) * 8);
         const unsigned ow[4] = {own.x, own.y, own.z, own.w};
         const unsigned pw[4] = {par.x, par.y, par.z, par.w};
         const int pos = kc < 4 ? (kpos >> 6) : (kpos & 63);
@@ -845,28 +963,20 @@
 
 __device__ __forceinline__ void phase_mix(const Params& p, int l, unsigned char* smem) {
   float* sm = (float*)smem;
-  constexpr int NSCAN = 192, NATT = 512 + 32;
   const int G = gridDim.x;
-  int nscan_blocks = G > NSCAN ? NSCAN : G;
-  int natt_blocks = G > NSCAN ? G - NSCAN : G;
-  int att_first = G > NSCAN ? NSCAN : 0;
-  if ((int)blockIdx.x < nscan_blocks) {
-    for (int it = blockIdx.x; it < NSCAN; it += nscan_blocks) {
-      int mix = it / 64, rem = it & 63, b = rem >> 3, h = (rem >> 1) & 3, dir = rem & 1;
-      if (mix == 0) scan_item<0>(p, l, b, h, dir, sm);
-      else if (mix == 1) scan_item<1>(p, l, b, h, dir, sm);
-      else scan_item<2>(p, l, b, h, dir, sm);
-    }
-  }
-  if ((int)blockIdx.x >= att_first) {
-    for (int it = blockIdx.x - att_first; it < NATT; it += natt_blocks) {
-      if (it < 512) {
-        int b = it >> 6, qb = (it >> 1) & 31, hk = it & 1;
-        attn_item(p, l, b, qb, hk, false, smem);
-      } else {
-        int r = it - 512, b = r >> 2, qb = (r >> 1) & 1, hk = r & 1;
-        attn_item(p, l, b, qb, hk, true, smem);
-      }
+  for (int it = blockIdx.x; it < 768; it += G) {
+    const int mix = it >> 8, rem = it & 255, b = rem >> 5, h = (rem >> 3) & 3, dir = (rem >> 2) & 1, rq = rem & 3;
+    if (mix == 0) scan2_item<0>(p, l, b, h, dir, rq, sm);
+    else if (mix == 1) scan2_item<1>(p, l, b, h, dir, rq, sm);
+    else scan2_item<2>(p, l, b, h, dir, rq, sm);
+  }
+  for (int it = blockIdx.x; it < 544; it += G) {
+    if (it < 512) {
+      int b = it >> 6, qb = (it >> 1) & 31, hk = it & 1;
+      attn_item(p, l, b, qb, hk, false, smem);
+    } else {
+      int r = it - 512, b = r >> 2, qb = (r >> 1) & 1, hk = r & 1;
+      attn_item(p, l, b, qb, hk, true, smem);
     }
   }
 }
@@ -880,6 +990,8 @@
   for (int r = blockIdx.x * 8 + wv; r < NROWS; r += gridDim.x * 8) {
     const int b = r / TPB, t = r - b * TPB;
     const bool has_prev = (t != 0) && (t != LC), has_next = (t != LC - 1) && (t != TPB - 1);
+    const int poff = has_prev ? PST : 0, noff = has_next ? PST : 0;
+    const float pmul = has_prev ? 1.f : 0.f, nmul = has_next ? 1.f : 0.f;
     u16* ys = YS + (size_t)r * YST;
     const u16* pr = P + (size_t)r * PST;
     float y[3][4];
@@ -901,13 +1013,13 @@
 #pragma unroll
       for (int i = 0; i < 4; i++) { float d = y[0][i] - mean; vs += d * d; }
       vs += __shfl_xor(vs, 1); vs += __shfl_xor(vs, 2); vs += __shfl_xor(vs, 4); vs += __shfl_xor(vs, 8);
-      const float rstd = rsqrtf(vs * (1.f / 64.f) + 64e-5f);
+      const float rstd = rsq(vs * (1.f / 64.f) + 64e-5f);
       float sg;
       {
         const int col = 896 + lane;
         float pv = bf2f(pr[PA + col]);
-        float pp = has_prev ? bf2f(pr[PA + col - PST]) : 0.f;
-        float pn = has_next ? bf2f(pr[PA + col + PST]) : 0.f;
+        float pp = bf2f(pr[PA + col - poff]) * pmul;
+        float pn = bf2f(pr[PA + col + noff]) * nmul;
         float xm = pv + (0.5f * (pp + pn) - pv) * p.rwkv_mu[l * 960 + col];
         sg = sigm(xm);
       }
@@ -924,8 +1036,8 @@
       for (int i = 0; i < 4; i++) {
         const int col = 512 + j0 + i;
         float pv = bf2f(pr[PA + col]);
-        float pp = has_prev ? bf2f(pr[PA + col - PST]) : 0.f;
-        float pn = has_next ? bf2f(pr[PA + col + PST]) : 0.f;
+        float pp = bf2f(pr[PA + col - poff]) * pmul;
+        float pn = bf2f(pr[PA + col + noff]) * nmul;
         float v = pv + (0.5f * (pp + pn) - pv) * p.rwkv_mu[l * 960 + col];
         float yn = (y[0][i] - mean) * rstd * p.rwkv_ln_g[l * 256 + j0 + i] + p.rwkv_ln_b[l * 256 + j0 + i];
         o[0][i] = (yn + bcs * v) * gate[i];
@@ -935,7 +1047,7 @@
     for (int m = 1; m < 3; m++) {
       float ss = y[m][0] * y[m][0] + y[m][1] * y[m][1] + y[m][2] * y[m][2] + y[m][3] * y[m][3];
       ss += __shfl_xor(ss, 1); ss += __shfl_xor(ss, 2); ss += __shfl_xor(ss, 4); ss += __shfl_xor(ss, 8);
-      const float inv = rsqrtf(ss * (1.f / 64.f) + 1e-6f);
+      const float inv = rsq(ss * (1.f / 64.f) + 1e-6f);
       const float* ng = (m == 1 ? p.gdn_norm_g : p.gla_norm_g) + l * 64 + (lane & 15) * 4;
       const u16* gp = pr + (m == 1 ? PB + 784 : PC + 544) + j0;
 #pragma unroll
@@ -986,10 +1098,16 @@
 }
 
 __global__ void __launch_bounds__(NTHR) hybrid_flow_mega(Params p, int ph0, int ph1) {
-  __shared__ __attribute__((aligned(16))) unsigned char smem[114688];
+  __shared__ __attribute__((aligned(16))) unsigned char smem[123392];
   cg::grid_group grid = cg::this_grid();
   for (int ph = ph0; ph < ph1; ph++) {
     run_phase(p, ph, smem);
+#ifdef DUPMASK
+    {
+      int sidx = ph >= 3 ? (ph - 3) % 9 : 10 + ph;
+      if ((DUPMASK >> sidx) & 1) { __syncthreads(); run_phase(p, ph, smem); }
+    }
+#endif
     if (ph + 1 < ph1) grid.sync();
   }
 }
```

Result: faster. 12.93 ms (-11.0%).
